# Optimization experiments

Hardware: AMD Instinct MI355X
Metric: run time of the kernel (lower is better)

The kernel has to match this reference:

```python
import math
import numpy as np
import jax
import jax.numpy as jnp
from jax import lax

D_MODEL = 1024
BATCH = 2
SEQ = 8192
DEPTH = 2

CTX_LEN = 256
GRID_W = 64
N_EVEN = (DEPTH + 1) // 2
N_ODD = DEPTH // 2

SSD_HEADS = 16
SSD_HEAD_DIM = 64
SSD_WIDTH = SSD_HEADS * SSD_HEAD_DIM
SSD_GROUPS = 2
SSD_STATE = 128
SSD_CHUNK = 128
CONV_K = 5
CONV_CH = SSD_WIDTH + 2 * SSD_GROUPS * SSD_STATE

GLA_HEADS = 4
GLA_KEY_DIM = 128
GLA_VAL_DIM = 256
GLA_K = GLA_HEADS * GLA_KEY_DIM
GLA_V = GLA_HEADS * GLA_VAL_DIM
GLA_RANK = 16
GLA_GATE_NORMALIZER = 16.0
GLA_CHUNK = 64

E_SPLITS = (SSD_WIDTH, CONV_CH, 2 * SSD_HEADS, GLA_K, GLA_K, GLA_V, GLA_V, 2 * GLA_RANK)
E_IN = SSD_WIDTH + CONV_CH + 2 * SSD_HEADS + 2 * GLA_K + 2 * GLA_V + 2 * GLA_RANK
E_MIX = SSD_WIDTH + GLA_V

ATT_HEADS = 16
ATT_KV_HEADS = 4
ATT_GROUP = ATT_HEADS // ATT_KV_HEADS
ATT_HEAD_DIM = 128
ATT_W = ATT_HEADS * ATT_HEAD_DIM
ATT_KV_W = ATT_KV_HEADS * ATT_HEAD_DIM
WINDOW = 128
ATT_BLOCK = 128
ROPE_BASE = 10000.0
ROPE_FREQS = ATT_HEAD_DIM // 4
O_IN = 2 * ATT_KV_W + 2 * ATT_W
NORM_EPS = 1e-6


def rms_norm(t, g):
    tf = t.astype(jnp.float32)
    y = tf * lax.rsqrt(jnp.mean(tf * tf, axis=-1, keepdims=True) + NORM_EPS)
    return (y * g.astype(jnp.float32)).astype(t.dtype)


def split_cols(t, sizes):
    idx = np.cumsum(np.array(sizes))[:-1].tolist()
    return jnp.split(t, idx, axis=-1)


def _flip(t):
    return jnp.flip(t, axis=1)


def adaln(cvec, w, b):
    mod = (jnp.dot(jax.nn.silu(cvec), w) + b)[:, None, :]
    return jnp.split(mod, 3, axis=-1)


def centered_dwconv(t, w, b):
    half = (w.shape[0] - 1) // 2
    out = lax.conv_general_dilated(t, w.astype(t.dtype)[:, None, :], window_strides=(1,), padding=[(half, half)],
                                   dimension_numbers=('NWC', 'WIO', 'NWC'), feature_group_count=t.shape[-1])
    return out + b.astype(t.dtype)


def ssd_scan(xs, dt, a, bm, cm, init):
    bsz, seq, _, hd = xs.shape
    T = SSD_CHUNK
    nc = seq // T
    G, R, N = SSD_GROUPS, SSD_HEADS // SSD_GROUPS, SSD_STATE
    xdt = (xs * dt[..., None]).reshape(bsz, nc, T, G, R, hd)
    cs = jnp.cumsum((dt * a).reshape(bsz, nc, T, G, R), axis=2)
    bm = bm.reshape(bsz, nc, T, G, N)
    cm = cm.reshape(bsz, nc, T, G, N)
    incl = jnp.tril(jnp.ones((T, T), bool))[:, :, None, None]
    seg = jnp.exp(jnp.where(incl, cs[:, :, :, None] - cs[:, :, None, :], -jnp.inf))
    cb = jnp.einsum('bcign,bcjgn->bcijg', cm, bm)
    y_diag = jnp.einsum('bcijg,bcijgr,bcjgrp->bcigrp', cb, seg, xdt)
    u = jnp.einsum('bctgn,bctgr,bctgrp->bcgrpn', bm, jnp.exp(cs[:, :, -1:] - cs), xdt)
    chunk_decay = jnp.exp(cs[:, :, -1])

    def step(state, inp):
        d, uc = inp
        return d[..., None, None] * state + uc, state

    final, starts = lax.scan(step, init, (jnp.moveaxis(chunk_decay, 1, 0), jnp.moveaxis(u, 1, 0)))
    starts = jnp.moveaxis(starts, 0, 1)
    y_off = jnp.einsum('bcign,bcigr,bcgrpn->bcigrp', cm, jnp.exp(cs), starts)
    return (y_diag + y_off).reshape(bsz, seq, SSD_HEADS, hd), final


def ssd_mixer(z, xbc, dt_raw, conv_w, conv_b, dt_bias, a_log, d_skip, norm_g, init):
    bsz, seq, _ = z.shape
    xbc = jax.nn.silu(centered_dwconv(xbc, conv_w, conv_b))
    xs, bm, cm = split_cols(xbc, (SSD_WIDTH, SSD_GROUPS * SSD_STATE, SSD_GROUPS * SSD_STATE))
    xs = xs.reshape(bsz, seq, SSD_HEADS, SSD_HEAD_DIM)
    bm = bm.reshape(bsz, seq, SSD_GROUPS, SSD_STATE)
    cm = cm.reshape(bsz, seq, SSD_GROUPS, SSD_STATE)
    dt = jax.nn.softplus(dt_raw.reshape(bsz, seq, 2, SSD_HEADS) + dt_bias.astype(jnp.float32))
    a = -jnp.exp(a_log.astype(jnp.float32))
    y_f, fin_f = ssd_scan(xs, dt[:, :, 0], a[0], bm, cm, init[0])
    y_b, fin_b = ssd_scan(_flip(xs), _flip(dt[:, :, 1]), a[1], _flip(bm), _flip(cm), init[1])
    y = y_f + _flip(y_b) + d_skip.astype(jnp.float32)[:, None] * xs
    gsz = SSD_WIDTH // SSD_GROUPS
    y = y.reshape(bsz, seq, SSD_GROUPS, gsz) * jax.nn.silu(z).reshape(bsz, seq, SSD_GROUPS, gsz)
    y = rms_norm(y, norm_g.reshape(SSD_GROUPS, gsz))
    return y.reshape(bsz, seq, SSD_WIDTH), (fin_f, fin_b)


def gla_scan(q, k, v, lg, init):
    bsz, seq, nh, dk = q.shape
    dv = v.shape[-1]
    T = GLA_CHUNK
    nc = seq // T
    q = q.reshape(bsz, nc, T, nh, dk) * (dk ** -0.5)
    k = k.reshape(bsz, nc, T, nh, dk)
    v = v.reshape(bsz, nc, T, nh, dv)
    cs = jnp.cumsum(lg.reshape(bsz, nc, T, nh, dk), axis=2)
    q_dec = q * jnp.exp(cs)
    att = jnp.einsum('bcihd,bcjhd->bchij', q_dec, k * jnp.exp(-cs))
    att = jnp.where(jnp.tril(jnp.ones((T, T), bool)), att, 0.0)
    o_intra = jnp.einsum('bchij,bcjhe->bcihe', att, v)
    u = jnp.einsum('bcthd,bcthe->bchde', k * jnp.exp(cs[:, :, -1:] - cs), v)
    chunk_decay = jnp.exp(cs[:, :, -1])

    def step(state, inp):
        d, uc = inp
        return d[..., None] * state + uc, state

    final, starts = lax.scan(step, init, (jnp.moveaxis(chunk_decay, 1, 0), jnp.moveaxis(u, 1, 0)))
    starts = jnp.moveaxis(starts, 0, 1)
    o_inter = jnp.einsum('bcthd,bchde->bcthe', q_dec, starts)
    return (o_intra + o_inter).reshape(bsz, seq, nh, dv), final


def gla_mixer(q, k, v, g, g_lr, gate_w, gate_b, norm_g, init):
    bsz, seq, _ = q.shape
    lr = g_lr.reshape(bsz, seq, 2, GLA_RANK)
    logits = jnp.einsum('bldr,drk->bldk', lr, gate_w.astype(jnp.float32)) + gate_b.astype(jnp.float32)
    lg = (jax.nn.log_sigmoid(logits) / GLA_GATE_NORMALIZER).reshape(bsz, seq, 2, GLA_HEADS, GLA_KEY_DIM)
    qh = q.reshape(bsz, seq, GLA_HEADS, GLA_KEY_DIM)
    kh = k.reshape(bsz, seq, GLA_HEADS, GLA_KEY_DIM)
    vh = v.reshape(bsz, seq, GLA_HEADS, GLA_VAL_DIM)
    o_f, fin_f = gla_scan(qh, kh, vh, lg[:, :, 0], init[0])
    o_b, fin_b = gla_scan(_flip(qh), _flip(kh), _flip(vh), _flip(lg[:, :, 1]), init[1])
    o = rms_norm(o_f + _flip(o_b), norm_g.reshape(GLA_HEADS, GLA_VAL_DIM)).reshape(bsz, seq, GLA_V)
    return o * jax.nn.silu(g), (fin_f, fin_b)


def even_layer(x, xc, c, c_ctx, norm_g, mod_w, mod_b, w_in, conv_w, conv_b, dt_bias, a_log, d_skip,
               ssd_norm, gla_gate_w, gla_gate_b, gla_norm, w_out, update_ctx):
    f32 = jnp.float32

    def branch_inputs(stream, cvec):
        shift, scale, gate = adaln(cvec, mod_w, mod_b)
        h = rms_norm(stream, norm_g) * (1 + scale) + shift
        return [p.astype(f32) for p in split_cols(jnp.dot(h, w_in), E_SPLITS)], gate

    def mixers(parts, ssd_init, gla_init):
        z, xbc, dt_raw, q, k, v, g, g_lr = parts
        y_ssd, ssd_fin = ssd_mixer(z, xbc, dt_raw, conv_w, conv_b, dt_bias, a_log, d_skip, ssd_norm, ssd_init)
        y_gla, gla_fin = gla_mixer(q, k, v, g, g_lr, gla_gate_w, gla_gate_b, gla_norm, gla_init)
        return jnp.concatenate([y_ssd, y_gla], axis=-1), ssd_fin, gla_fin

    bsz = x.shape[0]
    ssd0 = jnp.zeros((bsz, SSD_GROUPS, SSD_HEADS // SSD_GROUPS, SSD_HEAD_DIM, SSD_STATE), f32)
    gla0 = jnp.zeros((bsz, GLA_HEADS, GLA_KEY_DIM, GLA_VAL_DIM), f32)
    ctx_parts, ctx_gate = branch_inputs(xc, c_ctx[None])
    y_c, ssd_fin, gla_fin = mixers(ctx_parts, (ssd0, ssd0), (gla0, gla0))
    lat_parts, lat_gate = branch_inputs(x, c)
    y, _, _ = mixers(lat_parts, ssd_fin, gla_fin)
    x = x + (lat_gate * jnp.dot(y, w_out)).astype(x.dtype)
    if update_ctx:
        xc = xc + (ctx_gate * jnp.dot(y_c, w_out)).astype(xc.dtype)
    return x, xc


def axial_rope_tables(seq):
    rows = seq // GRID_W
    row = jnp.repeat(jnp.arange(rows, dtype=jnp.float32), GRID_W)
    col = jnp.tile(jnp.arange(GRID_W, dtype=jnp.float32), rows)
    inv = 1.0 / (ROPE_BASE ** (jnp.arange(ROPE_FREQS, dtype=jnp.float32) / ROPE_FREQS))
    ang = jnp.stack([row[:, None] * inv, col[:, None] * inv], axis=1)
    return jnp.cos(ang), jnp.sin(ang)


def apply_axial_rope(t, cos, sin):
    bsz, seq, nh, dh = t.shape
    t = t.reshape(bsz, seq, nh, 2, 2, ROPE_FREQS)
    t1, t2 = t[..., 0, :], t[..., 1, :]
    cs = cos[None, :, None]
    sn = sin[None, :, None]
    return jnp.stack([t1 * cs - t2 * sn, t2 * cs + t1 * sn], axis=-2).reshape(bsz, seq, nh, dh)


def _heads(t, n):
    return t.reshape(t.shape[0], t.shape[1], n, ATT_HEAD_DIM)


def band_blocks(t, nb):
    tp = jnp.pad(t, ((0, 0), (ATT_BLOCK, ATT_BLOCK), (0, 0), (0, 0)))
    tp = tp.reshape(t.shape[0], nb + 2, ATT_BLOCK, t.shape[2], t.shape[3])
    return jnp.concatenate([tp[:, :-2], tp[:, 1:-1], tp[:, 2:]], axis=2)


def band_mask(nb, seq):
    qpos = jnp.arange(nb)[:, None] * ATT_BLOCK + jnp.arange(ATT_BLOCK)[None]
    kpos = (jnp.arange(nb)[:, None] - 1) * ATT_BLOCK + jnp.arange(3 * ATT_BLOCK)[None]
    inside = (kpos >= 0) & (kpos < seq)
    return (jnp.abs(qpos[:, :, None] - kpos[:, None, :]) <= WINDOW) & inside[:, None, :]


def attend_with_sink(qb, key_sets, sink):
    scores = []
    for k, _, mask in key_sets:
        spec = 'bnqhgd,bnkhd->bnhgqk' if k.ndim == 5 else 'bnqhgd,bkhd->bnhgqk'
        s = jnp.einsum(spec, qb, k)
        if mask is not None:
            s = jnp.where(mask[None, :, None, None], s, -jnp.inf)
        scores.append(s)
    sink_l = sink.reshape(ATT_KV_HEADS, ATT_GROUP)[None, None, :, :, None, None]
    m = sink_l
    for s in scores:
        m = jnp.maximum(m, jnp.max(s, axis=-1, keepdims=True))
    denom = jnp.exp(sink_l - m)[..., 0]
    out = 0.0
    for s, (_, v, _) in zip(scores, key_sets):
        p = jnp.exp(s - m)
        denom = denom + jnp.sum(p, axis=-1)
        spec = 'bnhgqk,bnkhd->bnqhgd' if v.ndim == 5 else 'bnhgqk,bkhd->bnqhgd'
        out = out + jnp.einsum(spec, p, v)
    return out / jnp.moveaxis(denom, -1, 2)[..., None]


def odd_layer(x, xc, c, c_ctx, norm_g, mod_w, mod_b, w_in, q_norm, k_norm, sink, w_out, update_ctx):
    f32 = jnp.float32
    bsz, seq, _ = x.shape
    n_ctx = xc.shape[1]
    scale = ATT_HEAD_DIM ** -0.5
    sink = sink.astype(f32)
    c_shift, c_scale, c_gate = adaln(c_ctx[None], mod_w, mod_b)
    hc = rms_norm(xc, norm_g) * (1 + c_scale) + c_shift
    k_c, v_c = split_cols(jnp.dot(hc, w_in[:, :2 * ATT_KV_W]), (ATT_KV_W, ATT_KV_W))
    k_c = rms_norm(_heads(k_c, ATT_KV_HEADS), k_norm).astype(f32)
    v_c = _heads(v_c, ATT_KV_HEADS).astype(f32)
    shift, mscale, gate = adaln(c, mod_w, mod_b)
    h = rms_norm(x, norm_g) * (1 + mscale) + shift
    k, v, q, g = split_cols(jnp.dot(h, w_in), (ATT_KV_W, ATT_KV_W, ATT_W, ATT_W))
    cos, sin = axial_rope_tables(seq)
    q = apply_axial_rope(rms_norm(_heads(q, ATT_HEADS), q_norm).astype(f32), cos, sin)
    k = apply_axial_rope(rms_norm(_heads(k, ATT_KV_HEADS), k_norm).astype(f32), cos, sin)
    v = _heads(v, ATT_KV_HEADS).astype(f32)
    nb = seq // ATT_BLOCK
    qb = (q * scale).reshape(bsz, nb, ATT_BLOCK, ATT_KV_HEADS, ATT_GROUP, ATT_HEAD_DIM)
    o = attend_with_sink(qb, [(band_blocks(k, nb), band_blocks(v, nb), band_mask(nb, seq)), (k_c, v_c, None)], sink)
    o = o.reshape(bsz, seq, ATT_W) * jax.nn.silu(g.astype(f32))
    x = x + (gate * jnp.dot(o, w_out)).astype(x.dtype)
    if update_ctx:
        q_c, g_c = split_cols(jnp.dot(hc, w_in[:, 2 * ATT_KV_W:]), (ATT_W, ATT_W))
        q_c = rms_norm(_heads(q_c, ATT_HEADS), q_norm).astype(f32) * scale
        o_c = attend_with_sink(q_c.reshape(bsz, 1, n_ctx, ATT_KV_HEADS, ATT_GROUP, ATT_HEAD_DIM), [(k_c, v_c, None)], sink)
        o_c = o_c.reshape(bsz, n_ctx, ATT_W) * jax.nn.silu(g_c.astype(f32))
        xc = xc + (c_gate * jnp.dot(o_c, w_out)).astype(xc.dtype)
    return x, xc


def setup_inputs(seed: int = 0) -> dict:
    key = jax.random.key(seed)
    keys = list(jax.random.split(key, 32))
    f32 = jnp.float32

    def normal(shape, s):
        return jax.random.normal(keys.pop(), shape, f32) * s

    def gain(shape):
        return 1.0 + normal(shape, 0.02)

    E, O, D = N_EVEN, N_ODD, D_MODEL
    dt0 = jnp.exp(jax.random.uniform(keys.pop(), (E, 2, SSD_HEADS), f32, math.log(1e-3), math.log(1e-1)))
    a_log = jnp.log(jax.random.uniform(keys.pop(), (E, 2, SSD_HEADS), f32, 1.0, 16.0))
    return {
        'x': normal((BATCH, SEQ, D), 1.0),
        'c': normal((BATCH, D), 1.0),
        'ctx': normal((BATCH, CTX_LEN, D), 1.0),
        'c_ctx': normal((D,), 1.0),
        'e_norm': gain((E, D)),
        'e_mod_w': normal((E, D, 3 * D), 0.5 * D ** -0.5),
        'e_mod_b': normal((E, 3 * D), 0.02),
        'e_w_in': normal((E, D, E_IN), D ** -0.5),
        'e_conv_w': normal((E, CONV_K, CONV_CH), CONV_K ** -0.5),
        'e_conv_b': normal((E, CONV_CH), 0.02),
        'e_dt_bias': dt0 + jnp.log(-jnp.expm1(-dt0)),
        'e_a_log': a_log,
        'e_d_skip': gain((E, SSD_HEADS)),
        'e_ssd_norm': gain((E, SSD_WIDTH)),
        'e_gla_gate_w': normal((E, 2, GLA_RANK, GLA_K), GLA_RANK ** -0.5),
        'e_gla_gate_b': normal((E, 2, GLA_K), 0.1),
        'e_gla_norm': gain((E, GLA_V)),
        'e_w_out': normal((E, E_MIX, D), E_MIX ** -0.5),
        'o_norm': gain((O, D)),
        'o_mod_w': normal((O, D, 3 * D), 0.5 * D ** -0.5),
        'o_mod_b': normal((O, 3 * D), 0.02),
        'o_w_in': normal((O, D, O_IN), D ** -0.5),
        'o_q_norm': gain((O, ATT_HEAD_DIM)),
        'o_k_norm': gain((O, ATT_HEAD_DIM)),
        'o_sink': normal((O, ATT_HEADS), 0.5),
        'o_w_out': normal((O, ATT_W, D), ATT_W ** -0.5),
    }


def reference(x, c, ctx, c_ctx, e_norm, e_mod_w, e_mod_b, e_w_in, e_conv_w, e_conv_b, e_dt_bias, e_a_log,
              e_d_skip, e_ssd_norm, e_gla_gate_w, e_gla_gate_b, e_gla_norm, e_w_out, o_norm, o_mod_w, o_mod_b,
              o_w_in, o_q_norm, o_k_norm, o_sink, o_w_out):
    xc = ctx
    for i in range(DEPTH):
        update_ctx = i < DEPTH - 1
        j = i // 2
        if i % 2 == 0:
            x, xc = even_layer(x, xc, c, c_ctx, e_norm[j], e_mod_w[j], e_mod_b[j], e_w_in[j], e_conv_w[j],
                               e_conv_b[j], e_dt_bias[j], e_a_log[j], e_d_skip[j], e_ssd_norm[j],
                               e_gla_gate_w[j], e_gla_gate_b[j], e_gla_norm[j], e_w_out[j], update_ctx)
        else:
            x, xc = odd_layer(x, xc, c, c_ctx, o_norm[j], o_mod_w[j], o_mod_b[j], o_w_in[j], o_q_norm[j],
                              o_k_norm[j], o_sink[j], o_w_out[j], update_ctx)
    return x
```

## Files before the change

### kernel.hip

```cpp
#include <hip/hip_runtime.h>
#include <hip/hip_cooperative_groups.h>
#include <stdint.h>
#include <math.h>
#include <cstdio>
namespace cg = cooperative_groups;
#ifndef PROBE_SKIP
#define PROBE_SKIP 0
#endif
#ifndef PROBE_MASK
#define PROBE_MASK 0u
#endif

typedef unsigned short bf16_t;
#define DEV __device__ __forceinline__

DEV float bf2f(bf16_t v) { return __uint_as_float(((unsigned)v) << 16); }
typedef float f32x2_t __attribute__((ext_vector_type(2))); typedef __bf16 bf16x2_t __attribute__((ext_vector_type(2)));
DEV unsigned pk2(float lo, float hi) { const f32x2_t v = {lo, hi}; const bf16x2_t b = __builtin_convertvector(v, bf16x2_t); return __builtin_bit_cast(unsigned, b); }
DEV bf16_t f2bf(float f) { return (bf16_t)(pk2(f, 0.f) & 0xffffu); }
DEV float fexp(float x) { return __builtin_amdgcn_exp2f(x * 1.4426950408889634f); }
DEV float siluf(float x) { return x / (1.f + fexp(-x)); }
DEV float silu_fast(float x) { return x * __builtin_amdgcn_rcpf(1.f + fexp(-x)); }
DEV float softplusf(float x) { return x > 20.f ? x : log1pf(fexp(x)); }
DEV float logsigmoidf(float x) { return fminf(x, 0.f) - log1pf(fexp(-fabsf(x))); }

constexpr int D = 1024, NB = 2, SEQ = 8192, CTXL = 256;
constexpr int ML = NB * SEQ;
constexpr int MC = NB * CTXL;
constexpr int MA = ML + MC;
constexpr int NCH = MA / 128;
constexpr int E_IN = 5696, O_IN = 5120, E_INP = 5888;
constexpr float EPS = 1e-6f;

constexpr size_t MiB = 1u << 20;
constexpr int CW_CSQ = 8192;
constexpr size_t WS_CTL = 0;
constexpr size_t WS_SSQ1 = 64 * 1024;
constexpr size_t WS_CB = 160 * 1024;
constexpr size_t WS_MOD = 1 * MiB;
constexpr size_t WS_ROPE = 1 * MiB + 128 * 1024;
constexpr size_t WS_SDEC = 1 * MiB + 256 * 1024;
constexpr size_t WS_GDEC = 1 * MiB + 384 * 1024;
constexpr size_t WS_W1T = 2 * MiB;
constexpr size_t WS_W2T = 14 * MiB;
constexpr size_t WS_W3T = 18 * MiB;
constexpr size_t WS_W4T = 28 * MiB;
constexpr size_t WS_Y0 = 32 * MiB;
constexpr size_t WS_Q0 = 98 * MiB;
constexpr size_t WS_K0 = WS_Q0 + 16 * MiB + 512 * 1024;
constexpr size_t WS_V0 = 131 * MiB;
constexpr size_t WS_DTLR = 164 * MiB;
constexpr size_t WS_XC1 = 168 * MiB + 512 * 1024;
constexpr size_t WS_XBC = 171 * MiB;
constexpr size_t WS_STATE = 171 * MiB;
constexpr size_t WS_TAIL = 237 * MiB;
constexpr size_t WS_H1 = 98 * MiB;
constexpr size_t WS_K1 = 131 * MiB;
constexpr size_t WS_V1 = 147 * MiB + 512 * 1024;
constexpr size_t WS_Q1 = 32 * MiB;
constexpr size_t WS_G1 = 171 * MiB;

DEV int row_vec(int row) { return row < ML ? (row / SEQ) : 2; }

namespace pg8 {
constexpr int O_IN_ = 5120;
#define PG8_LAS __attribute__((address_space(3)))
typedef unsigned short bf16_t;
typedef short bf16x8 __attribute__((ext_vector_type(8)));
typedef float f32x4 __attribute__((ext_vector_type(4)));
typedef unsigned u32x4 __attribute__((ext_vector_type(4)));
constexpr int BM = 256, BK = 64, HALF = 128, HTB = HALF * BK * 2  , STAGE_BYTES = 8 * HTB, NXCD = 8, WGM = 8;

__host__ __device__ __forceinline__ int lds_byte(int r, int c) { const int st = (r >> 4) * 2 + (c >> 5), rr = r & 15, cc = c & 31, ob = rr * 64 + cc * 2; return st * 1024 + (ob ^ (((ob >> 9) & 1) << 5)); }
__host__ __device__ __forceinline__ void stage_rc(int b, int& R, int& C) { const int st = b / 1024, sb = b % 1024, swz = sb ^ (((sb >> 9) & 1) << 5); R = (st >> 1) * 16 + swz / 64; C = (st & 1) * 32 + (swz % 64) / 2; }
__host__ __device__ __forceinline__ int perm32(int rho) { const int n = rho >> 4, i = rho & 15; return 8 * (i >> 2) + 4 * n + (i & 3); }

struct Unit { int pm, pn; };
struct Gemm { const bf16_t* A; const bf16_t* Bt; int M, N, K; };

struct StaticOrder {
    int nM, nN, nwg, G, c;
    __host__ __device__ __forceinline__ void init(int M, int N, int G_, int c_) { nM = M / BM; nN = N / BM; nwg = nM * nN; G = G_; c = c_; }
    __host__ __device__ __forceinline__ bool next(int i, Unit& u) const {
        const long L = (long)i * G + c; if (L >= nwg) return false;
        int wgid = (int)L; { const int q = nwg / NXCD, r = nwg % NXCD, xcd = wgid % NXCD, off = wgid / NXCD; wgid = (xcd < r ? xcd * (q + 1) : r * (q + 1) + (xcd - r) * q) + off; }
        const int nig = WGM * nN, gid = wgid / nig, fm = gid * WGM, gsz = (nM - fm) < WGM ? (nM - fm) : WGM;
        u.pm = fm + ((wgid % nig) % gsz); u.pn = (wgid % nig) / gsz; return true;
    }
    __device__ __forceinline__ void a_ready(const Unit&) const {}
    __device__ __forceinline__ void done(const Unit&) const {}
};
__device__ __forceinline__ unsigned cvt_pk_bf16(float lo, float hi) { unsigned r; asm volatile("v_cvt_pk_bf16_f32 %0, %1, %2" : "=v"(r) : "v"(lo), "v"(hi)); return r; }
__device__ __forceinline__ float silu_e(float x) { return x * __builtin_amdgcn_rcpf(1.f + fexp(-x)); }

__device__ __forceinline__ void store_unit_bf16(const f32x4 (&acc)[2][2][4][2], bf16_t* base, int ld, int colt, bool act, const Unit& u, int wr, int wc, int fr, int fq) {
    const int row0 = u.pm * BM + wr * 64 + fr; const int col0 = colt + wc * 32 + 8 * fq;
#pragma unroll
    for (int ai = 0; ai < 2; ++ai)
#pragma unroll
        for (int m = 0; m < 4; ++m) { bf16_t* rowp = base + (size_t)(row0 + ai * HALF + m * 16) * ld + col0;
#pragma unroll
            for (int bj = 0; bj < 2; ++bj) { f32x4 v0 = acc[ai][bj][m][0], v1 = acc[ai][bj][m][1];
                if (act) { v0 = (f32x4){silu_e(v0[0]), silu_e(v0[1]), silu_e(v0[2]), silu_e(v0[3])}; v1 = (f32x4){silu_e(v1[0]), silu_e(v1[1]), silu_e(v1[2]), silu_e(v1[3])}; }
                u32x4 w; w.x = cvt_pk_bf16(v0[0], v0[1]); w.y = cvt_pk_bf16(v0[2], v0[3]); w.z = cvt_pk_bf16(v1[0], v1[1]); w.w = cvt_pk_bf16(v1[2], v1[3]);
                *(u32x4*)(rowp + bj * HALF) = w; } }
}
struct EpiProj0 {
    static constexpr bool PERM = true, AFTER_DRAIN = false;
    bf16_t *Y0, *XBC, *Q0, *K0, *V0; float* DTLR;
    __device__ __forceinline__ void operator()(const f32x4 (&acc)[2][2][4][2], const Unit& u, int wr, int wc, int fr, int fq) const {
        const int pn = u.pn;
        if (pn == 22) {
            if (wc < 2) { const int row0 = u.pm * BM + wr * 64 + fr;
#pragma unroll
                for (int ai = 0; ai < 2; ++ai)
#pragma unroll
                    for (int m = 0; m < 4; ++m) { float* rp = DTLR + (size_t)(row0 + ai * HALF + m * 16) * 64 + wc * 32 + 8 * fq; *(f32x4*)rp = acc[ai][0][m][0]; *(f32x4*)(rp + 4) = acc[ai][0][m][1]; } }
            return;
        }
        bf16_t* base; int ld, colt; bool act = false;
        if (pn < 8) { base = Y0; ld = 2048; colt = pn * 256; act = true; }
        else if (pn < 14) { base = XBC; ld = 1536; colt = (pn - 8) * 256; }
        else if (pn < 16) { base = Q0; ld = 512; colt = (pn - 14) * 256; }
        else if (pn < 18) { base = K0; ld = 512; colt = (pn - 16) * 256; }
        else { base = V0; ld = 1024; colt = (pn - 18) * 256; }
        store_unit_bf16(acc, base, ld, colt, act, u, wr, wc, fr, fq);
    }
};
struct EpiProj1 {
    static constexpr bool PERM = true, AFTER_DRAIN = false;
    bf16_t *K1, *V1, *Q1, *G1; const float *qn, *kn, *rope; PG8_LAS float* part; const float *ssq1, *cb;
    __device__ __forceinline__ void operator()(const f32x4 (&acc_)[2][2][4][2], const Unit& u, int wr, int wc, int fr, int fq) const {
        const int pn = u.pn; bf16_t* base; int ld, colt; bool act = false;
        f32x4 acc[2][2][4][2];
        { const float* cbp = cb + ((u.pm * BM) / 8192) * O_IN_ + pn * BM + wc * 32 + 8 * fq; f32x4 cbv[2][2];
#pragma unroll
          for (int bj = 0; bj < 2; ++bj)
#pragma unroll
              for (int n = 0; n < 2; ++n) cbv[bj][n] = *(const f32x4*)(cbp + bj * HALF + 4 * n);
#pragma unroll
          for (int ai = 0; ai < 2; ++ai)
#pragma unroll
              for (int m = 0; m < 4; ++m) { const float rs_ = __builtin_amdgcn_rsqf(ssq1[u.pm * BM + ai * HALF + wr * 64 + m * 16 + fr] * (1.f / 1024.f) + 1e-6f);
#pragma unroll
                  for (int bj = 0; bj < 2; ++bj)
#pragma unroll
                      for (int n = 0; n < 2; ++n) acc[ai][bj][m][n] = acc_[ai][bj][m][n] * rs_ + cbv[bj][n]; } }
        if (pn < 2) { base = K1; ld = 512; colt = pn * 256; }
        else if (pn < 4) { base = V1; ld = 512; colt = (pn - 2) * 256; }
        else if (pn < 12) { base = Q1; ld = 2048; colt = (pn - 4) * 256; }
        else { base = G1; ld = 2048; colt = (pn - 12) * 256; act = true; }
        const bool isk = pn < 2, isq = pn >= 4 && pn < 12;
        if (!(isk || isq)) { store_unit_bf16(acc, base, ld, colt, act, u, wr, wc, fr, fq); return; }
#pragma unroll
        for (int ai = 0; ai < 2; ++ai)
#pragma unroll
            for (int m = 0; m < 4; ++m)
#pragma unroll
                for (int bj = 0; bj < 2; ++bj) { const f32x4 x0 = acc[ai][bj][m][0], x1 = acc[ai][bj][m][1];
                    float s = (x0[0] * x0[0] + x0[1] * x0[1]) + (x0[2] * x0[2] + x0[3] * x0[3]) + (x1[0] * x1[0] + x1[1] * x1[1]) + (x1[2] * x1[2] + x1[3] * x1[3]);
                    s += __shfl_xor(s, 16); s += __shfl_xor(s, 32);
                    if (fq == 0) part[(ai * HALF + wr * 64 + m * 16 + fr) * 8 + bj * 4 + wc] = s; }
        asm volatile("s_waitcnt lgkmcnt(0)" ::: "memory"); __builtin_amdgcn_s_barrier(); asm volatile("" ::: "memory");
        const int a = wc >> 1, f0 = 16 * (wc & 1) + 4 * fq;
        const float* gn = (isq ? qn : kn) + a * 64 + f0;
        const f32x4 g0 = *(const f32x4*)gn, g1 = *(const f32x4*)(gn + 32);
        const float osc = isq ? 0.08838834764831845f * 1.4426950408889634f : 1.f;
        const int col0 = colt + wc * 32 + 8 * fq;
        f32x4 w_[2][2][4][2];
#pragma unroll
        for (int ai = 0; ai < 2; ++ai)
#pragma unroll
            for (int bj = 0; bj < 2; ++bj)
#pragma unroll
                for (int m = 0; m < 4; ++m) { w_[ai][bj][m][0] = acc[ai][bj][m][0]; w_[ai][bj][m][1] = acc[ai][bj][m][1]; }
#pragma unroll 1
        for (int m = 0; m < 4; ++m) {
#pragma unroll
            for (int ai = 0; ai < 2; ++ai) { const int rowl = ai * HALF + wr * 64 + m * 16 + fr, row = u.pm * BM + rowl, t = row & 8191, pos = a ? (t & 63) : (t >> 6);
                const f32x4 cs = *(const f32x4*)(rope + pos * 32 + f0), sn = *(const f32x4*)(rope + 4096 + pos * 32 + f0);
                bf16_t* rowp = base + (size_t)row * ld + col0;
#pragma unroll
                for (int bj = 0; bj < 2; ++bj) { const f32x4 p4 = *(const PG8_LAS f32x4*)(part + rowl * 8 + bj * 4);
                    const float rstd = __builtin_amdgcn_rsqf(((p4[0] + p4[1]) + (p4[2] + p4[3])) * (1.f / 128.f) + 1e-6f) * osc;
                    const f32x4 t1 = w_[ai][bj][0][0] * g0 * rstd, t2 = w_[ai][bj][0][1] * g1 * rstd;
                    const f32x4 o1 = t1 * cs - t2 * sn, o2 = t2 * cs + t1 * sn;
                    u32x4 w; w.x = cvt_pk_bf16(o1[0], o1[1]); w.y = cvt_pk_bf16(o1[2], o1[3]); w.z = cvt_pk_bf16(o2[0], o2[1]); w.w = cvt_pk_bf16(o2[2], o2[3]);
                    *(u32x4*)(rowp + bj * HALF) = w; } }
#pragma unroll
            for (int ai = 0; ai < 2; ++ai)
#pragma unroll
                for (int bj = 0; bj < 2; ++bj)
#pragma unroll
                    for (int n = 0; n < 2; ++n) { w_[ai][bj][0][n] = w_[ai][bj][1][n]; w_[ai][bj][1][n] = w_[ai][bj][2][n]; w_[ai][bj][2][n] = w_[ai][bj][3][n]; }
        }
    }
};
struct EpiResid {
    static constexpr bool PERM = false, AFTER_DRAIN = false;
    const float* res; float* out; const float* mod; bool do_store;
    __device__ __forceinline__ void operator()(const f32x4 (&acc)[2][2][4][2], const Unit& u, int wr, int wc, int fr, int fq) const {
        const int b = (u.pm * BM) / 8192; const float* gate = mod + b * 3072 + 2048;
        const int col0 = u.pn * BM + wc * 32 + 4 * fq;
        f32x4 gv[2][2];
#pragma unroll
        for (int bj = 0; bj < 2; ++bj)
#pragma unroll
            for (int n = 0; n < 2; ++n) gv[bj][n] = *(const f32x4*)(gate + col0 + bj * HALF + n * 16);
#pragma unroll
        for (int ai = 0; ai < 2; ++ai)
#pragma unroll
            for (int m = 0; m < 4; ++m) { const size_t off = (size_t)(u.pm * BM + ai * HALF + wr * 64 + m * 16 + fr) * 1024 + col0;
#pragma unroll
                for (int bj = 0; bj < 2; ++bj)
#pragma unroll
                    for (int n = 0; n < 2; ++n) { const f32x4 r = *(const f32x4*)(res + off + bj * HALF + n * 16); const f32x4 ov_ = r + gv[bj][n] * acc[ai][bj][m][n]; if (do_store) *(f32x4*)(out + off + bj * HALF + n * 16) = ov_; } }
    }
};
struct EpiResidH {
    static constexpr bool PERM = true, AFTER_DRAIN = false;
    const float* res; float* out; const float* mod0; const float* g1; const float* mod1; bf16_t* H; float* ssq1;
    __device__ __forceinline__ void operator()(const f32x4 (&acc)[2][2][4][2], const Unit& u, int wr, int wc, int fr, int fq) const {
        const int b = (u.pm * BM) / 8192; const float* gate = mod0 + b * 3072 + 2048; const float* sc1 = mod1 + b * 3072 + 1024;
        const int col0 = u.pn * BM + wc * 32 + 8 * fq;
        f32x4 gv[2][2], gs[2][2];
#pragma unroll
        for (int bj = 0; bj < 2; ++bj)
#pragma unroll
            for (int n = 0; n < 2; ++n) { const int c = col0 + bj * HALF + 4 * n; gv[bj][n] = *(const f32x4*)(gate + c); gs[bj][n] = *(const f32x4*)(g1 + c) * (*(const f32x4*)(sc1 + c) + 1.f); }
#pragma unroll
        for (int ai = 0; ai < 2; ++ai)
#pragma unroll
            for (int m = 0; m < 4; ++m) { const int row = u.pm * BM + ai * HALF + wr * 64 + m * 16 + fr; const size_t off = (size_t)row * 1024 + col0; float ss = 0.f;
#pragma unroll
                for (int bj = 0; bj < 2; ++bj) { const f32x4 x0 = *(const f32x4*)(res + off + bj * HALF) + gv[bj][0] * acc[ai][bj][m][0], x1 = *(const f32x4*)(res + off + bj * HALF + 4) + gv[bj][1] * acc[ai][bj][m][1];
                    *(f32x4*)(out + off + bj * HALF) = x0; *(f32x4*)(out + off + bj * HALF + 4) = x1;
                    ss += (x0[0] * x0[0] + x0[1] * x0[1]) + (x0[2] * x0[2] + x0[3] * x0[3]) + (x1[0] * x1[0] + x1[1] * x1[1]) + (x1[2] * x1[2] + x1[3] * x1[3]);
                    const f32x4 h0 = x0 * gs[bj][0], h1 = x1 * gs[bj][1];
                    u32x4 w; w.x = cvt_pk_bf16(h0[0], h0[1]); w.y = cvt_pk_bf16(h0[2], h0[3]); w.z = cvt_pk_bf16(h1[0], h1[1]); w.w = cvt_pk_bf16(h1[2], h1[3]);
                    *(u32x4*)(H + off + bj * HALF) = w; }
                ss += __shfl_xor(ss, 16); ss += __shfl_xor(ss, 32);
                if (fq == 0) atomicAdd(ssq1 + row, ss); }
    }
};
template <class Epi, class Sched, bool ALIGN_EPI = false, bool SP2 = false, bool RS = false>
__device__ __forceinline__ void gemm_phase(PG8_LAS unsigned char* lds, const Gemm g, const Sched& S, const Epi& E, const PG8_LAS float* rs = nullptr) {
    const int tid = threadIdx.x, wid = __builtin_amdgcn_readfirstlane(tid >> 6), lane = tid & 63, wr = wid >> 2, wc = wid & 3, fr = lane & 15, fq = lane >> 4;
    const int K = g.K, nt = K / BK;
    unsigned voffA[2], voffB[2];
#pragma unroll
    for (int i = 0; i < 2; ++i) { int R, C; stage_rc(tid * 16 + i * 8192, R, C); const int Rb = Epi::PERM ? ((R & ~31) + perm32(R & 31)) : R;
        voffA[i] = (unsigned)(R * K + C) * 2u; voffB[i] = (unsigned)(Rb * K + C) * 2u; }
    const size_t kstep = (size_t)(BK * 2);
    const size_t hstep = (size_t)HALF * K * 2;
    const size_t tstep = 2 * hstep;
    const unsigned ldsw = (unsigned)wid * 1024u;
    const int aoff = lds_byte(wr * 64 + fr, fq * 8), boff = lds_byte(wc * 32 + fr, fq * 8);
#define PG8_SA(b, h) (((b) * 2 + (h)) * HTB)
#define PG8_SB(b, h) ((4 + (b) * 2 + (h)) * HTB)
#define PG8_STAGE(bufoff, gbase, voff) do { _Pragma("unroll") for (int _i = 0; _i < 2; ++_i) \
        __builtin_amdgcn_global_load_lds((const unsigned*)((const char*)(gbase) + (voff)[_i]), (PG8_LAS unsigned*)(lds + (bufoff) + ldsw + _i * 8192), 16, 0, 0); } while (0)
#define PG8_LDA(dst, b, h) do { _Pragma("unroll") for (int m = 0; m < 4; ++m) _Pragma("unroll") for (int k = 0; k < 2; ++k) dst[m][k] = *(const PG8_LAS bf16x8*)(lds + PG8_SA(b, h) + aoff + m * 2048 + k * 1024); } while (0)
#define PG8_LDB(dst, b, h) do { _Pragma("unroll") for (int n = 0; n < 2; ++n) _Pragma("unroll") for (int k = 0; k < 2; ++k) dst[n][k] = *(const PG8_LAS bf16x8*)(lds + PG8_SB(b, h) + boff + n * 2048 + k * 1024); } while (0)
#define PG8_MMA(ai, bj, At, Bt) do { __builtin_amdgcn_s_setprio(1); _Pragma("unroll") for (int m = 0; m < 4; ++m) _Pragma("unroll") for (int n = 0; n < 2; ++n) _Pragma("unroll") for (int k = 0; k < 2; ++k) \
        acc[ai][bj][m][n] = __builtin_amdgcn_mfma_f32_16x16x32_bf16(Bt[n][k], At[m][k], acc[ai][bj][m][n], 0, 0, 0); __builtin_amdgcn_s_setprio(0); } while (0)
#define PG8_WAIT_V(n) asm volatile("s_waitcnt vmcnt(" #n ")" ::: "memory")
#define PG8_WAIT_L(n) asm volatile("s_waitcnt lgkmcnt(" #n ")" ::: "memory")
#define PG8_BAR __builtin_amdgcn_s_barrier()
#define PG8_SCHED __builtin_amdgcn_sched_barrier(0)
    Unit cur, nxt; int ui = 0;
    if (!S.next(0, cur)) return;
    f32x4 acc[2][2][4][2];
#pragma unroll
    for (int a = 0; a < 2; ++a)
#pragma unroll
        for (int b = 0; b < 2; ++b)
#pragma unroll
            for (int m = 0; m < 4; ++m)
#pragma unroll
                for (int n = 0; n < 2; ++n) acc[a][b][m][n] = (f32x4){0.f, 0.f, 0.f, 0.f};
    bf16x8 At[4][2], B0[2][2], B1[2][2];
    const char* cA = (const char*)g.A + (size_t)cur.pm * tstep; const char* cB = (const char*)g.Bt + (size_t)cur.pn * tstep;
    S.a_ready(cur);
    if constexpr (SP2) {
        PG8_STAGE(PG8_SB(0, 0), cB, voffB); PG8_STAGE(PG8_SB(0, 1), cB + hstep, voffB); PG8_STAGE(PG8_SA(0, 0), cA, voffA); PG8_STAGE(PG8_SA(0, 1), cA + hstep, voffA);
        if (wr == 1) PG8_BAR;
        PG8_WAIT_V(2); PG8_BAR;
        PG8_STAGE(PG8_SB(1, 0), cB + kstep, voffB); PG8_STAGE(PG8_SA(1, 0), cA + kstep, voffA); PG8_STAGE(PG8_SB(1, 1), cB + hstep + kstep, voffB);
        PG8_WAIT_V(6); PG8_BAR;
    } else {
        PG8_STAGE(PG8_SB(0, 0), cB, voffB); PG8_STAGE(PG8_SA(0, 0), cA, voffA); PG8_STAGE(PG8_SB(0, 1), cB + hstep, voffB); PG8_STAGE(PG8_SA(0, 1), cA + hstep, voffA);
        if (wr == 1) PG8_BAR;
        PG8_WAIT_V(4); PG8_BAR;
        PG8_STAGE(PG8_SB(1, 0), cB + kstep, voffB); PG8_STAGE(PG8_SA(1, 0), cA + kstep, voffA); PG8_STAGE(PG8_SB(1, 1), cB + hstep + kstep, voffB);
        PG8_WAIT_V(6); PG8_BAR;
    }
    for (;;) {
        const bool has_next = S.next(ui + 1, nxt);
        const char* nA = has_next ? (const char*)g.A + (size_t)nxt.pm * tstep : cA; const char* nB = has_next ? (const char*)g.Bt + (size_t)nxt.pn * tstep : cB;
        for (int t = 0; t < nt; t += 2) {
            if constexpr (RS) { if (t == 8 || t == 16) { const int sel = (t == 16);
#pragma unroll
                for (int ai = 0; ai < 2; ++ai)
#pragma unroll
                    for (int m = 0; m < 4; ++m) { const float sc = rs[(ai * HALF + wr * 64 + m * 16 + fr) * 2 + sel];
#pragma unroll
                        for (int bj = 0; bj < 2; ++bj)
#pragma unroll
                            for (int n = 0; n < 2; ++n) acc[ai][bj][m][n] = acc[ai][bj][m][n] * sc; } } }
            const bool last = (t == nt - 2);
            const char* a1 = cA + (size_t)(t + 1) * kstep;
            const char* a2 = last ? nA : cA + (size_t)(t + 2) * kstep; const char* b2 = last ? nB : cB + (size_t)(t + 2) * kstep;
            const char* a3 = a2 + kstep; const char* b3 = b2 + kstep;
            if (last && has_next) S.a_ready(nxt);
            if constexpr (SP2) {
            PG8_LDB(B0, 0, 0); PG8_LDB(B1, 0, 1); PG8_SCHED; PG8_LDA(At, 0, 0); PG8_STAGE(PG8_SA(1, 1), a1 + hstep, voffA);
            PG8_WAIT_V(8); PG8_WAIT_L(0); PG8_BAR; PG8_MMA(0, 0, At, B0); PG8_MMA(0, 1, At, B1); PG8_BAR; PG8_SCHED;
            PG8_LDA(At, 0, 1); PG8_STAGE(PG8_SB(0, 0), b2, voffB); PG8_STAGE(PG8_SB(0, 1), b2 + hstep, voffB); PG8_STAGE(PG8_SA(0, 0), a2, voffA);
            PG8_WAIT_V(8); PG8_WAIT_L(0); PG8_BAR; PG8_MMA(1, 0, At, B0); PG8_MMA(1, 1, At, B1); PG8_BAR; PG8_SCHED;
            PG8_LDB(B0, 1, 0); PG8_LDB(B1, 1, 1); PG8_SCHED; PG8_LDA(At, 1, 0); PG8_STAGE(PG8_SA(0, 1), a2 + hstep, voffA);
            PG8_WAIT_V(8); PG8_WAIT_L(0); PG8_BAR; PG8_MMA(0, 0, At, B0); PG8_MMA(0, 1, At, B1); PG8_BAR; PG8_SCHED;
            PG8_LDA(At, 1, 1); PG8_STAGE(PG8_SB(1, 0), b3, voffB); PG8_STAGE(PG8_SB(1, 1), b3 + hstep, voffB); PG8_STAGE(PG8_SA(1, 0), a3, voffA);
            PG8_WAIT_V(8); PG8_WAIT_L(0); PG8_BAR; PG8_MMA(1, 0, At, B0); PG8_MMA(1, 1, At, B1); PG8_BAR; PG8_SCHED;
            } else {
            PG8_LDB(B0, 0, 0); PG8_SCHED; PG8_LDA(At, 0, 0); PG8_STAGE(PG8_SA(1, 1), a1 + hstep, voffA);
            PG8_WAIT_L(8); PG8_BAR; PG8_WAIT_L(0); PG8_MMA(0, 0, At, B0); PG8_BAR; PG8_SCHED;
            PG8_LDB(B1, 0, 1); PG8_STAGE(PG8_SB(0, 0), b2, voffB);
            PG8_BAR; PG8_WAIT_L(0); PG8_MMA(0, 1, At, B1); PG8_BAR;
            PG8_LDA(At, 0, 1); PG8_STAGE(PG8_SA(0, 0), a2, voffA);
            PG8_BAR; PG8_WAIT_L(0); PG8_MMA(1, 0, At, B0); PG8_BAR; PG8_SCHED;
            PG8_STAGE(PG8_SB(0, 1), b2 + hstep, voffB);
            PG8_WAIT_V(6); PG8_BAR; PG8_MMA(1, 1, At, B1); PG8_BAR;
            PG8_LDB(B0, 1, 0); PG8_SCHED; PG8_LDA(At, 1, 0); PG8_STAGE(PG8_SA(0, 1), a2 + hstep, voffA);
            PG8_WAIT_L(8); PG8_BAR; PG8_WAIT_L(0); PG8_MMA(0, 0, At, B0); PG8_BAR; PG8_SCHED;
            PG8_LDB(B1, 1, 1); PG8_STAGE(PG8_SB(1, 0), b3, voffB);
            PG8_BAR; PG8_WAIT_L(0); PG8_MMA(0, 1, At, B1); PG8_BAR;
            PG8_LDA(At, 1, 1); PG8_STAGE(PG8_SA(1, 0), a3, voffA);
            PG8_BAR; PG8_WAIT_L(0); PG8_MMA(1, 0, At, B0); PG8_BAR; PG8_SCHED;
            PG8_STAGE(PG8_SB(1, 1), b3 + hstep, voffB);
            PG8_WAIT_V(6); PG8_BAR; PG8_MMA(1, 1, At, B1); PG8_BAR;
            }
        }
        if constexpr (ALIGN_EPI) { if (wr == 0) PG8_BAR; }
        if constexpr (!Epi::AFTER_DRAIN) { E(acc, cur, wr, wc, fr, fq); S.done(cur); }
        if (!has_next) break;
#pragma unroll
        for (int a = 0; a < 2; ++a)
#pragma unroll
            for (int b = 0; b < 2; ++b)
#pragma unroll
                for (int m = 0; m < 4; ++m)
#pragma unroll
                    for (int n = 0; n < 2; ++n) acc[a][b][m][n] = (f32x4){0.f, 0.f, 0.f, 0.f};
        cur = nxt; cA = nA; cB = nB; ++ui;
        if constexpr (ALIGN_EPI) { if (wr == 1) PG8_BAR; }
    }
    PG8_WAIT_V(0);
    if constexpr (!ALIGN_EPI) { if (wr == 0) PG8_BAR; }
    PG8_BAR;
    if constexpr (Epi::AFTER_DRAIN) { E.fused(acc, cur, wr, wc, fr, fq, lds, wid, lane); S.done(cur); }
#undef PG8_SA
#undef PG8_SB
#undef PG8_STAGE
#undef PG8_LDA
#undef PG8_LDB
#undef PG8_MMA
#undef PG8_WAIT_V
#undef PG8_WAIT_L
#undef PG8_BAR
#undef PG8_SCHED
}
}
#define LAS __attribute__((address_space(3)))
typedef unsigned v4u __attribute__((ext_vector_type(4)));
typedef float f32x4 __attribute__((ext_vector_type(4)));
typedef short bf16x8 __attribute__((ext_vector_type(8)));
#define LDS_WAIT() asm volatile("s_waitcnt lgkmcnt(0)" ::: "memory")
constexpr int NWAVES = 8;
constexpr int LDS_BYTES = 147456;
constexpr int MISC_OFF = 147456 - 128;

struct Params { const float* in[26]; float* out; unsigned char* ws; int ph_lo, ph_hi, rep, pad; };

DEV int virt_block() { const int G = (int)gridDim.x, b = (int)blockIdx.x; return (G % 8 == 0) ? (b % 8) * (G / 8) + b / 8 : b; }
DEV float wave_sum(float v) {
#pragma unroll
  for (int o = 1; o < 64; o <<= 1) v += __shfl_xor(v, o);
  return v;
}

DEV int w1_dest_row(int n) {
  if (n < 1024) return n;
  if (n < 2560) return 2048 + (n - 1024);
  if (n < 2592) return 5632 + (n - 2560);
  if (n < 3104) return 3584 + (n - 2592);
  if (n < 3616) return 4096 + (n - 3104);
  if (n < 4640) return 4608 + (n - 3616);
  if (n < 5664) return 1024 + (n - 4640);
  return n;
}
DEV int qk_pos(int d) { const int a = d >> 6, s = (d >> 5) & 1, f = d & 31; return 32 * (2 * a + (f >> 4)) + 8 * ((f >> 2) & 3) + 4 * s + (f & 3); }
DEV void transpose_item(const float* W, int K, int N, int k0, int n0, bf16_t* WT, int drow0, LAS float* scr, int lane, int headbase = -1, const float* kscale = nullptr, const float* shv = nullptr, float* cb = nullptr) {
  { float wv_[32];
#pragma unroll
    for (int i = 0; i < 32; ++i) { const int kk = 2 * i + (lane >> 5); wv_[i] = W[(size_t)(k0 + kk) * N + n0 + (lane & 31)]; }
#pragma unroll
    for (int i = 0; i < 32; ++i) { const int kk = 2 * i + (lane >> 5); scr[kk * 33 + (lane & 31)] = wv_[i]; } }
  LDS_WAIT(); asm volatile("" ::: "memory");
  if (cb) {
    const int nn = lane & 31, hf = lane >> 5; float s0 = 0.f, s1 = 0.f, s2 = 0.f;
#pragma unroll 8
    for (int i = 0; i < 32; ++i) { const float w = scr[(hf * 32 + i) * 33 + nn]; const int k = k0 + hf * 32 + i; s0 += shv[k] * w; s1 += shv[3072 + k] * w; s2 += shv[6144 + k] * w; }
    s0 += __shfl_xor(s0, 32); s1 += __shfl_xor(s1, 32); s2 += __shfl_xor(s2, 32);
    if (hf == 0) { const int drow = headbase >= 0 ? headbase + qk_pos((n0 & 127) + nn) : drow0 + nn; atomicAdd(cb + drow, s0); atomicAdd(cb + N + drow, s1); atomicAdd(cb + 2 * N + drow, s2); } }
  const int c = lane & 7;
#pragma unroll
  for (int j = 0; j < 4; ++j) { const int n = (lane >> 3) + 8 * j; const LAS float* s = scr + (8 * c) * 33 + n;
    f32x4 k0s = {1.f, 1.f, 1.f, 1.f}, k1s = k0s; if (kscale) { k0s = *(const f32x4*)(kscale + k0 + 8 * c); k1s = *(const f32x4*)(kscale + k0 + 8 * c + 4); }
    v4u o; o.x = pk2(s[0 * 33] * k0s.x, s[1 * 33] * k0s.y); o.y = pk2(s[2 * 33] * k0s.z, s[3 * 33] * k0s.w); o.z = pk2(s[4 * 33] * k1s.x, s[5 * 33] * k1s.y); o.w = pk2(s[6 * 33] * k1s.z, s[7 * 33] * k1s.w);
    const int drow = headbase >= 0 ? headbase + qk_pos((n0 & 127) + n) : drow0 + n;
    *(v4u*)(WT + (size_t)drow * K + k0 + 8 * c) = o; }
  LDS_WAIT(); asm volatile("" ::: "memory");
}
DEV void prologue_phase(const Params& p, LAS unsigned char* lds) {
  const int tid = threadIdx.x, lane = tid & 63, wave = tid >> 6;
  unsigned char* ws = p.ws;
  float* MOD = (float*)(ws + WS_MOD);
  {
    LAS float* sc = (LAS float*)lds;
    LAS float* part = (LAS float*)(lds + 12288);
    for (int i = tid; i < 3072; i += 512) { const int v = i >> 10, k = i & 1023; const float cv = v < 2 ? p.in[1][v * 1024 + k] : p.in[3][k]; sc[i] = siluf(cv); }
    __syncthreads();
    for (int task = blockIdx.x; task < 192; task += gridDim.x) {
      const int l = task / 96, n0 = (task % 96) * 32; const float* w = l ? p.in[19] : p.in[5]; const float* bb = l ? p.in[20] : p.in[6];
      const int col = tid & 31, ks = tid >> 5;
      float a0 = 0.f, a1 = 0.f, a2 = 0.f;
#pragma unroll 64
      for (int k = ks * 64; k < ks * 64 + 64; ++k) { const float wv = w[(size_t)k * 3072 + n0 + col]; a0 += sc[k] * wv; a1 += sc[1024 + k] * wv; a2 += sc[2048 + k] * wv; }
      part[(ks * 3 + 0) * 32 + col] = a0; part[(ks * 3 + 1) * 32 + col] = a1; part[(ks * 3 + 2) * 32 + col] = a2;
      __syncthreads();
      if (tid < 96) { const int v = tid >> 5; float s = bb[n0 + col];
#pragma unroll
        for (int q = 0; q < 16; ++q) s += part[(q * 3 + v) * 32 + col];
        MOD[(l * 3 + v) * 3072 + n0 + col] = s; }
      __syncthreads();
    }
  }
  if (blockIdx.x == gridDim.x - 1) { float* rope = (float*)(ws + WS_ROPE);
    for (int idx = tid; idx < 4096; idx += 512) { const int pos = idx >> 5, f = idx & 31; const float inv = 1.0f / powf(10000.f, (float)f / 32.f); const float ang = (float)pos * inv; rope[idx] = cosf(ang); rope[4096 + idx] = sinf(ang); } }
  { v4u* z = (v4u*)(ws + WS_W1T + (size_t)E_IN * 1024 * 2); const v4u zero = {0u, 0u, 0u, 0u};
    for (int i = blockIdx.x * 512 + tid; i < (E_INP - E_IN) * 1024 * 2 / 16; i += gridDim.x * 512) z[i] = zero; }
  __syncthreads();
  {
    LAS float* scr = (LAS float*)(lds + wave * 16384);
    const int gw = blockIdx.x * NWAVES + wave, NGW = gridDim.x * NWAVES;
    constexpr int I1 = 16 * 178;
    const int nfree = (NGW > 192 * NWAVES) ? NGW - 192 * NWAVES : 0;
    for (int it = gw; it < I1; it = (it < NGW && nfree > 0 && gw >= 192 * NWAVES) ? NGW + (gw - 192 * NWAVES) : ((nfree > 0 && gw >= 192 * NWAVES) ? it + nfree : (nfree > 0 ? I1 : it + NGW))) {
      const int kb = it / 178, nb = it % 178; transpose_item(p.in[7], 1024, E_IN, 64 * kb, 32 * nb, (bf16_t*)(ws + WS_W1T), w1_dest_row(32 * nb), scr, lane); }
  }
}
DEV void late_weights(const Params& p, LAS unsigned char* lds, int vblock, int nvblocks) {
  const int lane = threadIdx.x & 63, wave = threadIdx.x >> 6; unsigned char* ws = p.ws;
  LAS float* scr = (LAS float*)(lds + wave * 16384);
  constexpr int I2 = 32 * 32, I3 = 16 * 160, I4 = 32 * 32;
  for (int it = vblock * NWAVES + wave; it < I2 + I3 + I4; it += nvblocks * NWAVES) {
    int r = it;
    if (r < I2) { const int kb = r / 32, nb = r % 32; transpose_item(p.in[17], 2048, 1024, 64 * kb, 32 * nb, (bf16_t*)(ws + WS_W2T), 32 * nb, scr, lane, -1, kb < 16 ? p.in[13] : nullptr); continue; }
    r -= I2;
    if (r < I3) { const int kb = r / 160, nb = r % 160, n0 = 32 * nb; const bool qk = n0 < 512 || (n0 >= 1024 && n0 < 3072);
      transpose_item(p.in[21], 1024, O_IN, 64 * kb, n0, (bf16_t*)(ws + WS_W3T), n0, scr, lane, qk ? (n0 & ~127) : -1, nullptr, (const float*)(ws + WS_MOD) + 3 * 3072, (float*)(ws + WS_CB)); continue; } r -= I3;
    { const int kb = r / 32, nb = r % 32; transpose_item(p.in[25], 2048, 1024, 64 * kb, 32 * nb, (bf16_t*)(ws + WS_W4T), 32 * nb, scr, lane); }
  }
}
DEV void prep_phase(const float* xlat, const float* xctx, const float* g, const float* mod, bf16_t* H) {
  const int lane = threadIdx.x & 63, wave = threadIdx.x >> 6, NW = gridDim.x * NWAVES;
  for (int row = blockIdx.x * NWAVES + wave; row < MA; row += 2 * NW) {
    const int row2 = row + NW; const bool has2 = row2 < MA;
    const float* s0 = row < ML ? xlat + (size_t)row * D : xctx + (size_t)(row - ML) * D;
    const float* s1 = has2 ? (row2 < ML ? xlat + (size_t)row2 * D : xctx + (size_t)(row2 - ML) * D) : s0;
    f32x4 v0[4], v1[4]; float ss0 = 0.f, ss1 = 0.f;
#pragma unroll
    for (int j = 0; j < 4; ++j) { v0[j] = *(const f32x4*)(s0 + 4 * lane + 256 * j); v1[j] = *(const f32x4*)(s1 + 4 * lane + 256 * j); }
#pragma unroll
    for (int j = 0; j < 4; ++j) { ss0 += (v0[j].x * v0[j].x + v0[j].y * v0[j].y) + (v0[j].z * v0[j].z + v0[j].w * v0[j].w); ss1 += (v1[j].x * v1[j].x + v1[j].y * v1[j].y) + (v1[j].z * v1[j].z + v1[j].w * v1[j].w); }
#pragma unroll
    for (int o = 1; o < 64; o <<= 1) { ss0 += __shfl_xor(ss0, o); ss1 += __shfl_xor(ss1, o); }
    const float r0 = rsqrtf(ss0 * (1.f / D) + EPS), r1 = rsqrtf(ss1 * (1.f / D) + EPS);
    const float* m0 = mod + row_vec(row) * 3072; const float* m1 = mod + row_vec(has2 ? row2 : row) * 3072;
#pragma unroll
    for (int j = 0; j < 4; ++j) { const int k = 4 * lane + 256 * j; const f32x4 gg = *(const f32x4*)(g + k);
      { const f32x4 sc = *(const f32x4*)(m0 + 1024 + k), sh = *(const f32x4*)(m0 + k); const f32x4 o = v0[j] * r0 * gg * (sc + 1.f) + sh;
        *(unsigned long long*)(H + (size_t)row * D + k) = (unsigned long long)pk2(o.x, o.y) | ((unsigned long long)pk2(o.z, o.w) << 32); }
      if (has2) { const f32x4 sc = *(const f32x4*)(m1 + 1024 + k), sh = *(const f32x4*)(m1 + k); const f32x4 o = v1[j] * r1 * gg * (sc + 1.f) + sh;
        *(unsigned long long*)(H + (size_t)row2 * D + k) = (unsigned long long)pk2(o.x, o.y) | ((unsigned long long)pk2(o.z, o.w) << 32); } }
  }
}
template <class F> DEV void small_gemm(const bf16_t* A, int lda, const bf16_t* Bt, int ldb, int K, int Mrows, int Ncols, F f) {
  const int lane = threadIdx.x & 63, wid = threadIdx.x >> 6, mt = wid >> 2, nt = wid & 3, r = lane & 15, q = lane >> 4;
  const int ntn = Ncols / 64, ntasks = (Mrows / 32) * ntn;
  for (int task = blockIdx.x; task < ntasks; task += gridDim.x) {
    const int row0 = (task / ntn) * 32 + mt * 16, col0 = (task % ntn) * 64 + nt * 16;
    const bf16_t* ap = A + (size_t)(row0 + r) * lda + 8 * q; const bf16_t* bp = Bt + (size_t)(col0 + r) * ldb + 8 * q;
    f32x4 acc = {0.f, 0.f, 0.f, 0.f};
#pragma unroll 8
    for (int k = 0; k < K; k += 32) { const bf16x8 a = *(const bf16x8*)(ap + k), b = *(const bf16x8*)(bp + k); acc = __builtin_amdgcn_mfma_f32_16x16x32_bf16(a, b, acc, 0, 0, 0); }
#pragma unroll
    for (int j = 0; j < 4; ++j) f(row0 + q * 4 + j, col0 + r, acc[j]);
  }
}

template <class F> DEV void small_gemm_splitk(const bf16_t* A, int lda, const bf16_t* Bt, int ldb, int K, int Mrows, int Ncols, LAS unsigned char* lds, float* rowsum  , const float* ssq  , F f) {
  const int tid = threadIdx.x, lane = tid & 63, wid = tid >> 6, r = lane & 15, q = lane >> 4;
  LAS float* red = (LAS float*)lds;
  const int ntn = Ncols / 64, ntasks = (Mrows / 32) * ntn, kw = K / 8;
  for (int task = virt_block(); task < ntasks; task += gridDim.x) {
    const int row0 = (task / ntn) * 32, col0 = (task % ntn) * 64;
    asm volatile("s_waitcnt vmcnt(0)" ::: "memory");
    const bf16_t* ap = A + (size_t)(row0 + r) * lda + wid * kw + 8 * q; const bf16_t* bp = Bt + (size_t)(col0 + r) * ldb + wid * kw + 8 * q;
    f32x4 acc[2][4];
#pragma unroll
    for (int mt = 0; mt < 2; ++mt)
#pragma unroll
      for (int nt = 0; nt < 4; ++nt) acc[mt][nt] = (f32x4){0.f, 0.f, 0.f, 0.f};
#pragma unroll 4
    for (int k = 0; k < kw; k += 32) {
      bf16x8 a[2], b[4];
#pragma unroll
      for (int mt = 0; mt < 2; ++mt) a[mt] = *(const bf16x8*)(ap + (size_t)(16 * mt) * lda + k);
#pragma unroll
      for (int nt = 0; nt < 4; ++nt) b[nt] = *(const bf16x8*)(bp + (size_t)(16 * nt) * ldb + k);
#pragma unroll
      for (int mt = 0; mt < 2; ++mt)
#pragma unroll
        for (int nt = 0; nt < 4; ++nt) acc[mt][nt] = __builtin_amdgcn_mfma_f32_16x16x32_bf16(a[mt], b[nt], acc[mt][nt], 0, 0, 0);
    }
    __syncthreads();
#pragma unroll
    for (int mt = 0; mt < 2; ++mt)
#pragma unroll
      for (int nt = 0; nt < 4; ++nt)
#pragma unroll
        for (int j = 0; j < 4; ++j) { const int rl = 16 * mt + 4 * q + j; float sc = 1.f;
          if (ssq && wid < 4) { const float* sp = ssq + ((size_t)(row0 + rl) * 2 + (wid >> 1)) * 2; sc = rsqrtf((sp[0] + sp[1]) * (1.f / 512.f) + EPS); }
          red[wid * 2048 + rl * 64 + 16 * nt + r] = acc[mt][nt][j] * sc; }
    __syncthreads();
#pragma unroll
    for (int o = 0; o < 4; ++o) { const int e = tid + 512 * o; float s = 0.f;
#pragma unroll
      for (int w = 0; w < 8; ++w) s += red[w * 2048 + e];
      float rv = f(row0 + (e >> 6), col0 + (e & 63), s, __shfl_xor(s, 1));
      if (rowsum) { rv = wave_sum(rv); if (lane == 0) atomicAdd(rowsum + row0 + (e >> 6), rv); } }
  }
}

DEV void qknorm_phase(bf16_t* Q1, bf16_t* K1, const float* qn, const float* kn, const float* rope, bool wr) {
  const int lane = threadIdx.x & 63, wave = threadIdx.x >> 6, hl = lane >> 4, d0 = (lane & 15) * 8;
  const float scale = 0.08838834764831845f * 1.4426950408889634f;
  float gq[8], gk[8];
#pragma unroll
  for (int e = 0; e < 8; ++e) { gq[e] = qn[d0 + e] * scale; gk[e] = kn[d0 + e]; }
  const int ax = d0 >> 6, sgn = (d0 >> 5) & 1, f0 = d0 & 31;
  for (int row = blockIdx.x * NWAVES + wave; row < MA; row += gridDim.x * NWAVES) {
    const bool lat = row < ML;
    v4u raw[5];
    raw[0] = *(const v4u*)(K1 + (size_t)row * 512 + hl * 128 + d0);
    if (lat) {
#pragma unroll
      for (int g = 0; g < 4; ++g) raw[1 + g] = *(const v4u*)(Q1 + (size_t)row * 2048 + (g * 4 + hl) * 128 + d0);
    }
    float cs[8], sn[8];
    if (lat) { const int t = row % SEQ, pos = ax ? (t & 63) : (t >> 6);
      const f32x4 c0 = *(const f32x4*)(rope + pos * 32 + f0), c1 = *(const f32x4*)(rope + pos * 32 + f0 + 4), s0 = *(const f32x4*)(rope + 4096 + pos * 32 + f0), s1 = *(const f32x4*)(rope + 4096 + pos * 32 + f0 + 4);
      cs[0] = c0.x; cs[1] = c0.y; cs[2] = c0.z; cs[3] = c0.w; cs[4] = c1.x; cs[5] = c1.y; cs[6] = c1.z; cs[7] = c1.w;
      sn[0] = s0.x; sn[1] = s0.y; sn[2] = s0.z; sn[3] = s0.w; sn[4] = s1.x; sn[5] = s1.y; sn[6] = s1.z; sn[7] = s1.w; }
    const int ng = lat ? 5 : 1;
#pragma unroll
    for (int g = 0; g < 5; ++g) {
      if (g < ng) {
        const v4u rv = raw[g];
        float v[8] = {__uint_as_float(rv.x << 16), __uint_as_float(rv.x & 0xffff0000u), __uint_as_float(rv.y << 16), __uint_as_float(rv.y & 0xffff0000u), __uint_as_float(rv.z << 16), __uint_as_float(rv.z & 0xffff0000u), __uint_as_float(rv.w << 16), __uint_as_float(rv.w & 0xffff0000u)};
        float ss = 0.f;
#pragma unroll
        for (int e = 0; e < 8; ++e) ss += v[e] * v[e];
        ss += __shfl_xor(ss, 1); ss += __shfl_xor(ss, 2); ss += __shfl_xor(ss, 4); ss += __shfl_xor(ss, 8);
        const float rstd = rsqrtf(ss * (1.f / 128.f) + EPS);
#pragma unroll
        for (int e = 0; e < 8; ++e) v[e] *= rstd * (g == 0 ? gk[e] : gq[e]);
        if (lat) {
#pragma unroll
          for (int e = 0; e < 8; ++e) { const float o = __shfl_xor(v[e], 4); v[e] = sgn ? (v[e] * cs[e] + o * sn[e]) : (v[e] * cs[e] - o * sn[e]); }
        }
        v4u ov; ov.x = pk2(v[0], v[1]); ov.y = pk2(v[2], v[3]); ov.z = pk2(v[4], v[5]); ov.w = pk2(v[6], v[7]);
        if (wr) { if (g == 0) *(v4u*)(K1 + (size_t)row * 512 + hl * 128 + d0) = ov; else *(v4u*)(Q1 + (size_t)row * 2048 + ((g - 1) * 4 + hl) * 128 + d0) = ov; }
      }
    }
  }
}
typedef short s16x4 __attribute__((ext_vector_type(4)));
DEV s16x4 tr_read(const LAS bf16_t* p) { return __builtin_bit_cast(s16x4, __builtin_amdgcn_ds_read_tr16_b64_v4i16((LAS s16x4*)p)); }
DEV void attn_phase(bf16_t* Q1, const bf16_t* K1, const bf16_t* V1, const bf16_t* G1, const float* sink, const float* qn, const float* kn, LAS unsigned char* lds, bool wr) {
  constexpr int KP = 136, VP = 144;
  LAS bf16_t* Ks = (LAS bf16_t*)lds;
  LAS bf16_t* Vs = (LAS bf16_t*)(lds + 2 * 64 * KP * 2);
  LAS float* dsc = (LAS float*)(lds + 2 * 64 * KP * 2 + 2 * 64 * VP * 2);
  const int tid = threadIdx.x, lane = tid & 63, wid = tid >> 6, r = lane & 15, Qd = lane >> 4;
  float mb;
  { float a = fmaxf(fabsf(qn[lane]), fabsf(qn[64 + lane])), b = fmaxf(fabsf(kn[lane]), fabsf(kn[64 + lane]));
#pragma unroll
    for (int o = 1; o < 64; o <<= 1) { a = fmaxf(a, __shfl_xor(a, o)); b = fmaxf(b, __shfl_xor(b, o)); }
    mb = a * b * 11.313708498984761f * 1.4426950408889634f; }
  const int skey = tid >> 4, sch = tid & 15;
  float gk[8];
  { const int dA = ((sch >> 2) >> 1) * 64 + 16 * ((sch >> 2) & 1) + 4 * (sch & 3); const f32x4 ga = *(const f32x4*)(kn + dA), gb_ = *(const f32x4*)(kn + dA + 32);
    gk[0] = ga.x; gk[1] = ga.y; gk[2] = ga.z; gk[3] = ga.w; gk[4] = gb_.x; gk[5] = gb_.y; gk[6] = gb_.z; gk[7] = gb_.w; }
  int task = virt_block(); if (task >= 1024) return;
  int b, kvh, qt, hq, qoff, tlo, nband, ntile; size_t qrow0;
  bf16x8 qf[2][4]; v4u kreg[2], vreg[2];
#define SET_TASK(tk) do { b = (tk) >> 9; kvh = ((tk) >> 7) & 3; qt = (tk) & 127; hq = kvh * 4 + (wid >> 1); qoff = (wid & 1) * 32; qrow0 = (size_t)b * SEQ + qt * 64 + qoff; \
    tlo = (2 - qt) > 0 ? (2 - qt) : 0; { const int thi_ = (129 - qt) < 4 ? (129 - qt) : 4; nband = thi_ - tlo + 1; } ntile = nband + 4; } while (0)
#define LOAD_Q() do { _Pragma("unroll") for (int m_ = 0; m_ < 2; ++m_) _Pragma("unroll") for (int ks_ = 0; ks_ < 4; ++ks_) qf[m_][ks_] = *(const bf16x8*)(Q1 + (qrow0 + 16 * m_ + r) * 2048 + hq * 128 + ks_ * 32 + 8 * Qd); } while (0)
#define TILE_ROW0(i) ((i) < nband ? (size_t)b * SEQ + (size_t)(qt - 2 + tlo + (i)) * 64 : (size_t)ML + b * CTXL + ((i) - nband) * 64)
#define LOAD_TILE(i) do { const size_t r0_ = TILE_ROW0(i); _Pragma("unroll") for (int h_ = 0; h_ < 2; ++h_) { const size_t go_ = (r0_ + skey + 32 * h_) * 512 + kvh * 128 + sch * 8; kreg[h_] = *(const v4u*)(K1 + go_); vreg[h_] = *(const v4u*)(V1 + go_); } } while (0)
#define STORE_TILE(buf, ti) do { const bool ctx_ = (ti) >= nband; _Pragma("unroll") for (int h_ = 0; h_ < 2; ++h_) { v4u kw_ = kreg[h_]; \
      if (ctx_) { float v_[8] = {__uint_as_float(kw_.x << 16), __uint_as_float(kw_.x & 0xffff0000u), __uint_as_float(kw_.y << 16), __uint_as_float(kw_.y & 0xffff0000u), __uint_as_float(kw_.z << 16), __uint_as_float(kw_.z & 0xffff0000u), __uint_as_float(kw_.w << 16), __uint_as_float(kw_.w & 0xffff0000u)}; \
        float ss_ = 0.f; _Pragma("unroll") for (int e_ = 0; e_ < 8; ++e_) ss_ += v_[e_] * v_[e_]; \
        ss_ += __shfl_xor(ss_, 1); ss_ += __shfl_xor(ss_, 2); ss_ += __shfl_xor(ss_, 4); ss_ += __shfl_xor(ss_, 8); \
        const float rs_ = rsqrtf(ss_ * (1.f / 128.f) + EPS); _Pragma("unroll") for (int e_ = 0; e_ < 8; ++e_) v_[e_] *= rs_ * gk[e_]; \
        kw_.x = pk2(v_[0], v_[1]); kw_.y = pk2(v_[2], v_[3]); kw_.z = pk2(v_[4], v_[5]); kw_.w = pk2(v_[6], v_[7]); } \
      *(LAS v4u*)(Ks + (buf) * 64 * KP + (skey + 32 * h_) * KP + sch * 8) = kw_; *(LAS v4u*)(Vs + (buf) * 64 * VP + (skey + 32 * h_) * VP + sch * 8) = vreg[h_]; } } while (0)
  SET_TASK(task); LOAD_Q(); LOAD_TILE(0);
  for (;;) {
    __syncthreads();
    STORE_TILE(0, 0);
    __syncthreads();
    f32x4 o[2][8];
#pragma unroll
    for (int m = 0; m < 2; ++m)
#pragma unroll
      for (int n = 0; n < 8; ++n) o[m][n] = (f32x4){0.f, 0.f, 0.f, 0.f};
    float lsum[2] = {0.f, 0.f};
    for (int i = 0; i < ntile; ++i) {
      const int buf = i & 1;
      if (i + 1 < ntile) LOAD_TILE(i + 1);
      const int mtype = (i < nband) ? ((tlo + i) == 0 ? 1 : ((tlo + i) == 4 ? 2 : 0)) : 0;
      const LAS bf16_t* Kb = Ks + buf * 64 * KP; const LAS bf16_t* Vb = Vs + buf * 64 * VP;
      f32x4 s[4][2];
#pragma unroll
      for (int t = 0; t < 4; ++t) { s[t][0] = (f32x4){-mb, -mb, -mb, -mb}; s[t][1] = (f32x4){-mb, -mb, -mb, -mb}; }
      {
        bf16x8 kA[2], kB[2];
#define LDK(dst, g_) do { _Pragma("unroll") for (int q_ = 0; q_ < 2; ++q_) dst[q_] = *(const LAS bf16x8*)(Kb + (16 * (((g_) & 1) * 2 + q_) + r) * KP + ((g_) >> 1) * 32 + 8 * Qd); } while (0)
#define MMK(src_, g_) do { _Pragma("unroll") for (int q_ = 0; q_ < 2; ++q_) { const int t_ = ((g_) & 1) * 2 + q_, ks_ = (g_) >> 1; s[t_][0] = __builtin_amdgcn_mfma_f32_16x16x32_bf16(src_[q_], qf[0][ks_], s[t_][0], 0, 0, 0); s[t_][1] = __builtin_amdgcn_mfma_f32_16x16x32_bf16(src_[q_], qf[1][ks_], s[t_][1], 0, 0, 0); } } while (0)
        LDK(kA, 0); LDK(kB, 1); __builtin_amdgcn_sched_barrier(0);
        MMK(kA, 0); __builtin_amdgcn_sched_barrier(0); LDK(kA, 2); __builtin_amdgcn_sched_barrier(0);
        MMK(kB, 1); __builtin_amdgcn_sched_barrier(0); LDK(kB, 3); __builtin_amdgcn_sched_barrier(0);
        MMK(kA, 2); __builtin_amdgcn_sched_barrier(0); LDK(kA, 4); __builtin_amdgcn_sched_barrier(0);
        MMK(kB, 3); __builtin_amdgcn_sched_barrier(0); LDK(kB, 5); __builtin_amdgcn_sched_barrier(0);
        MMK(kA, 4); __builtin_amdgcn_sched_barrier(0); LDK(kA, 6); __builtin_amdgcn_sched_barrier(0);
        MMK(kB, 5); __builtin_amdgcn_sched_barrier(0); LDK(kB, 7); __builtin_amdgcn_sched_barrier(0);
        MMK(kA, 6); __builtin_amdgcn_sched_barrier(0);
        MMK(kB, 7); __builtin_amdgcn_sched_barrier(0);
#undef LDK
#undef MMK
      }
      bf16x8 pa[2][2];
#define EXP_BLOCK(MT) do { _Pragma("unroll") for (int m = 0; m < 2; ++m) { const int qi = qoff + 16 * m + r; \
        _Pragma("unroll") for (int t = 0; t < 4; ++t) { float pv[4]; \
          _Pragma("unroll") for (int j = 0; j < 4; ++j) { const int kj = 16 * t + 4 * Qd + j; float pj = __builtin_amdgcn_exp2f(s[t][m][j]); \
            if (MT == 1) pj = (kj >= qi) ? pj : 0.f; else if (MT == 2) pj = (kj <= qi) ? pj : 0.f; \
            pv[j] = pj; lsum[m] += pj; } \
          const unsigned w0 = pk2(pv[0], pv[1]), w1 = pk2(pv[2], pv[3]); \
          pa[m][t >> 1][(t & 1) * 4 + 0] = (short)(w0 & 0xffff); pa[m][t >> 1][(t & 1) * 4 + 1] = (short)(w0 >> 16); \
          pa[m][t >> 1][(t & 1) * 4 + 2] = (short)(w1 & 0xffff); pa[m][t >> 1][(t & 1) * 4 + 3] = (short)(w1 >> 16); } } } while (0)
      if (mtype == 0) EXP_BLOCK(0); else if (mtype == 1) EXP_BLOCK(1); else EXP_BLOCK(2);
#undef EXP_BLOCK
      {
        bf16x8 vA[4], vB[4];
#define LDV(dst, g_) do { _Pragma("unroll") for (int q_ = 0; q_ < 4; ++q_) { const int k2_ = (g_) >> 1, n_ = ((g_) & 1) * 4 + q_; \
          const s16x4 lo = tr_read(Vb + (32 * k2_ + 4 * Qd + (r >> 2)) * VP + 16 * n_ + 4 * (r & 3)); const s16x4 hi = tr_read(Vb + (32 * k2_ + 16 + 4 * Qd + (r >> 2)) * VP + 16 * n_ + 4 * (r & 3)); \
          dst[q_] = (bf16x8){lo[0], lo[1], lo[2], lo[3], hi[0], hi[1], hi[2], hi[3]}; } } while (0)
#define MMV(src_, g_) do { _Pragma("unroll") for (int q_ = 0; q_ < 4; ++q_) { const int k2_ = (g_) >> 1, n_ = ((g_) & 1) * 4 + q_; \
          o[0][n_] = __builtin_amdgcn_mfma_f32_16x16x32_bf16(pa[0][k2_], src_[q_], o[0][n_], 0, 0, 0); o[1][n_] = __builtin_amdgcn_mfma_f32_16x16x32_bf16(pa[1][k2_], src_[q_], o[1][n_], 0, 0, 0); } } while (0)
        LDV(vA, 0); LDV(vB, 1); __builtin_amdgcn_sched_barrier(0);
        MMV(vA, 0); __builtin_amdgcn_sched_barrier(0); LDV(vA, 2); __builtin_amdgcn_sched_barrier(0);
        MMV(vB, 1); __builtin_amdgcn_sched_barrier(0); LDV(vB, 3); __builtin_amdgcn_sched_barrier(0);
        MMV(vA, 2); __builtin_amdgcn_sched_barrier(0);
        MMV(vB, 3); __builtin_amdgcn_sched_barrier(0);
#undef LDV
#undef MMV
      }
      if (i + 1 < ntile) STORE_TILE(buf ^ 1, i + 1);
      __syncthreads();
    }
    const int hq_c = hq; const size_t qrow0_c = qrow0;
    const int ntask = task + (int)gridDim.x; const bool more = ntask < 1024;
    if (more) { SET_TASK(ntask); LOAD_Q(); LOAD_TILE(0); }
    const float sk = __builtin_amdgcn_exp2f(sink[hq_c] * 1.4426950408889634f - mb);
#pragma unroll
    for (int m = 0; m < 2; ++m) { float l = lsum[m]; l += __shfl_xor(l, 16); l += __shfl_xor(l, 32); if (Qd == 0) dsc[wid * 32 + 16 * m + r] = 1.f / (l + sk); }
    LDS_WAIT(); asm volatile("" ::: "memory");
    { LAS bf16_t* stg = (LAS bf16_t*)lds + wid * 32 * 136;
#pragma unroll
      for (int m = 0; m < 2; ++m)
#pragma unroll
        for (int j = 0; j < 4; ++j) { const float inv = dsc[wid * 32 + 16 * m + 4 * Qd + j];
#pragma unroll
          for (int n = 0; n < 8; ++n) stg[(16 * m + 4 * Qd + j) * 136 + 16 * n + r] = f2bf(o[m][n][j] * inv); }
      LDS_WAIT(); asm volatile("" ::: "memory");
#pragma unroll
      for (int q = 0; q < 8; ++q) { const int c = lane + 64 * q, rowl = c >> 4, ch = c & 15; const size_t go = (qrow0_c + rowl) * 2048 + hq_c * 128 + ch * 8;
        const v4u ov = *(const LAS v4u*)(stg + rowl * 136 + ch * 8), gv = *(const v4u*)(G1 + go);
        v4u w; w.x = pk2(__uint_as_float(ov.x << 16) * __uint_as_float(gv.x << 16), __uint_as_float(ov.x & 0xffff0000u) * __uint_as_float(gv.x & 0xffff0000u));
        w.y = pk2(__uint_as_float(ov.y << 16) * __uint_as_float(gv.y << 16), __uint_as_float(ov.y & 0xffff0000u) * __uint_as_float(gv.y & 0xffff0000u));
        w.z = pk2(__uint_as_float(ov.z << 16) * __uint_as_float(gv.z << 16), __uint_as_float(ov.z & 0xffff0000u) * __uint_as_float(gv.z & 0xffff0000u));
        w.w = pk2(__uint_as_float(ov.w << 16) * __uint_as_float(gv.w << 16), __uint_as_float(ov.w & 0xffff0000u) * __uint_as_float(gv.w & 0xffff0000u));
        if (wr) *(v4u*)(Q1 + go) = w; }
      LDS_WAIT(); asm volatile("" ::: "memory"); }
    if (!more) break;
    task = ntask;
  }
#undef TILE_ROW0
#undef LOAD_TILE
#undef STORE_TILE
#undef SET_TASK
#undef LOAD_Q
}

constexpr size_t DO_SDT = 50 * MiB, DO_SCS = 53 * MiB;
constexpr size_t WS_SSQ = 237 * MiB;
DEV unsigned short bfbits(float f) { return f2bf(f); }
DEV void ssd_prep_phase(const bf16_t* XBC, const float* cw, const float* cb, bf16_t* XC, const float* DTLR, const float* dt_bias, const float* a_log, float* SDT, float* SCS, float* SDEC) {
  const int gtid = blockIdx.x * 512 + threadIdx.x, gth = gridDim.x * 512;
  for (int it = gtid; it < (MA / 32) * 192; it += gth) {
    const int rg = it / 192, c8 = (it % 192) * 8, row0 = rg * 32;
    int t0, len;
    if (row0 < ML) { t0 = row0 % SEQ; len = SEQ; } else { t0 = (row0 - ML) % CTXL; len = CTXL; }
    float w[5][8], bias[8];
#pragma unroll
    for (int k = 0; k < 5; ++k) { const f32x4 w0 = *(const f32x4*)(cw + k * 1536 + c8), w1 = *(const f32x4*)(cw + k * 1536 + c8 + 4);
      w[k][0] = w0.x; w[k][1] = w0.y; w[k][2] = w0.z; w[k][3] = w0.w; w[k][4] = w1.x; w[k][5] = w1.y; w[k][6] = w1.z; w[k][7] = w1.w; }
    { const f32x4 b0 = *(const f32x4*)(cb + c8), b1 = *(const f32x4*)(cb + c8 + 4); bias[0] = b0.x; bias[1] = b0.y; bias[2] = b0.z; bias[3] = b0.w; bias[4] = b1.x; bias[5] = b1.y; bias[6] = b1.z; bias[7] = b1.w; }
    const v4u zero4 = {0u, 0u, 0u, 0u};
#pragma unroll 1
    for (int hf = 0; hf < 2; ++hf) {
    v4u xr[20];
#pragma unroll
    for (int q = 0; q < 20; ++q) { const int tt = t0 + 16 * hf - 2 + q; xr[q] = (tt >= 0 && tt < len) ? *(const v4u*)(XBC + (size_t)(row0 + 16 * hf - 2 + q) * 1536 + c8) : zero4; }
    v4u win[4] = {xr[0], xr[1], xr[2], xr[3]};
#pragma unroll
    for (int i0 = 0; i0 < 16; ++i0) { const int i = 16 * hf + i0;
      const v4u nx = xr[i0 + 4];
      float acc[8];
#pragma unroll
      for (int e = 0; e < 8; ++e) acc[e] = bias[e];
#define CONV_TAP(k, xv) do { acc[0] += w[k][0] * __uint_as_float((xv).x << 16); acc[1] += w[k][1] * __uint_as_float((xv).x & 0xffff0000u); acc[2] += w[k][2] * __uint_as_float((xv).y << 16); acc[3] += w[k][3] * __uint_as_float((xv).y & 0xffff0000u); \
        acc[4] += w[k][4] * __uint_as_float((xv).z << 16); acc[5] += w[k][5] * __uint_as_float((xv).z & 0xffff0000u); acc[6] += w[k][6] * __uint_as_float((xv).w << 16); acc[7] += w[k][7] * __uint_as_float((xv).w & 0xffff0000u); } while (0)
      CONV_TAP(0, win[0]); CONV_TAP(1, win[1]); CONV_TAP(2, win[2]); CONV_TAP(3, win[3]); CONV_TAP(4, nx);
#undef CONV_TAP
      v4u o; o.x = pk2(silu_fast(acc[0]), silu_fast(acc[1])); o.y = pk2(silu_fast(acc[2]), silu_fast(acc[3])); o.z = pk2(silu_fast(acc[4]), silu_fast(acc[5])); o.w = pk2(silu_fast(acc[6]), silu_fast(acc[7]));
      *(v4u*)(XC + (size_t)(row0 + i) * 1536 + c8) = o;
      win[0] = win[1]; win[1] = win[2]; win[2] = win[3]; win[3] = nx;
    } }
  }
  {
    const int lane = threadIdx.x & 63, wave = threadIdx.x >> 6, cl = lane & 7, seg = lane >> 3;
    for (int wt = blockIdx.x * NWAVES + wave; wt < NCH * 4; wt += gridDim.x * NWAVES) {
      const int gc = wt >> 2, col = (wt & 3) * 8 + cl, dir = col >> 4, h = col & 15;
      const float a = -fexp(a_log[col]), bias = dt_bias[col];
      float dtv[16], v[16]; float run = 0.f;
#pragma unroll
      for (int u = 0; u < 16; ++u) { const int s = seg * 16 + u, t = dir ? 127 - s : s; dtv[u] = softplusf(DTLR[((size_t)gc * 128 + t) * 64 + col] + bias); }
#pragma unroll
      for (int u = 0; u < 16; ++u) { run += dtv[u] * a; v[u] = run; }
      float off = 0.f;
#pragma unroll
      for (int sgi = 0; sgi < 7; ++sgi) { const float tot = __shfl(run, cl + 8 * sgi); off += (sgi < seg) ? tot : 0.f; }
#pragma unroll
      for (int u = 0; u < 16; ++u) { const int s = seg * 16 + u, t = dir ? 127 - s : s; const size_t row = (size_t)gc * 128 + t; SDT[row * 32 + col] = dtv[u]; SCS[row * 32 + col] = v[u] + off; }
      if (seg == 7) SDEC[(gc * 16 + h) * 2 + dir] = fexp(run + off);
    }
  }
}
DEV void ssd_u_phase(const bf16_t* XC, const float* SDT, const float* SCS, bf16_t* ST, LAS unsigned char* lds) {
  constexpr int XP = 272, BP = 144;
  LAS bf16_t* Xs = (LAS bf16_t*)lds; LAS bf16_t* Bs = (LAS bf16_t*)(lds + 128 * XP * 2); LAS float* wtab = (LAS float*)(lds + 128 * XP * 2 + 128 * BP * 2);
  const int tid = threadIdx.x, lane = tid & 63, wid = tid >> 6, r = lane & 15, Qd = lane >> 4, hl = wid >> 1, dir = wid & 1;
  for (int task = virt_block(); task < NCH * 4; task += gridDim.x) {
    const int gc = task >> 2, g = (task >> 1) & 1, hh = task & 1; const size_t r0 = (size_t)gc * 128; const int h0 = g * 8 + hh * 4;
    __syncthreads();
#pragma unroll
    for (int i = 0; i < 8; ++i) { const int cid = tid + 512 * i, row = cid >> 5, ch = cid & 31; *(LAS v4u*)(Xs + row * XP + ch * 8) = *(const v4u*)(XC + (r0 + row) * 1536 + h0 * 64 + ch * 8); }
#pragma unroll
    for (int i = 0; i < 4; ++i) { const int cid = tid + 512 * i, row = cid >> 4, ch = cid & 15; *(LAS v4u*)(Bs + row * BP + ch * 8) = *(const v4u*)(XC + (r0 + row) * 1536 + 1024 + g * 128 + ch * 8); }
    if (tid < 256) { const int d_ = tid >> 7, t = tid & 127;
      const f32x4 ce = *(const f32x4*)(SCS + (r0 + (d_ ? 0 : 127)) * 32 + d_ * 16 + h0), ct = *(const f32x4*)(SCS + (r0 + t) * 32 + d_ * 16 + h0), dt = *(const f32x4*)(SDT + (r0 + t) * 32 + d_ * 16 + h0);
      wtab[(0 * 2 + d_) * 128 + t] = fexp(ce.x - ct.x) * dt.x; wtab[(1 * 2 + d_) * 128 + t] = fexp(ce.y - ct.y) * dt.y; wtab[(2 * 2 + d_) * 128 + t] = fexp(ce.z - ct.z) * dt.z; wtab[(3 * 2 + d_) * 128 + t] = fexp(ce.w - ct.w) * dt.w; }
    __syncthreads();
    const LAS float* wt = wtab + wid * 128;
    bf16_t* Sp = ST + ((((size_t)gc * 16 + h0 + hl) * 2 + dir) * 64) * 128;
#pragma unroll 1
    for (int pp = 0; pp < 2; ++pp) {
      f32x4 acc[8][2];
#pragma unroll
      for (int nt = 0; nt < 8; ++nt) { acc[nt][0] = (f32x4){0.f, 0.f, 0.f, 0.f}; acc[nt][1] = (f32x4){0.f, 0.f, 0.f, 0.f}; }
#pragma unroll
      for (int k = 0; k < 4; ++k) {
        const f32x4 wlo = *(const LAS f32x4*)(wt + 32 * k + 4 * Qd), whi = *(const LAS f32x4*)(wt + 32 * k + 16 + 4 * Qd);
        bf16x8 xf[2];
#pragma unroll
        for (int pt = 0; pt < 2; ++pt) {
          const s16x4 lo = tr_read(Xs + (32 * k + 4 * Qd + (r >> 2)) * XP + hl * 64 + 32 * pp + 16 * pt + 4 * (r & 3));
          const s16x4 hi = tr_read(Xs + (32 * k + 16 + 4 * Qd + (r >> 2)) * XP + hl * 64 + 32 * pp + 16 * pt + 4 * (r & 3));
          const unsigned w0 = pk2(bf2f((bf16_t)lo[0]) * wlo[0], bf2f((bf16_t)lo[1]) * wlo[1]), w1 = pk2(bf2f((bf16_t)lo[2]) * wlo[2], bf2f((bf16_t)lo[3]) * wlo[3]);
          const unsigned w2 = pk2(bf2f((bf16_t)hi[0]) * whi[0], bf2f((bf16_t)hi[1]) * whi[1]), w3 = pk2(bf2f((bf16_t)hi[2]) * whi[2], bf2f((bf16_t)hi[3]) * whi[3]);
          xf[pt] = (bf16x8){(short)(w0 & 0xffff), (short)(w0 >> 16), (short)(w1 & 0xffff), (short)(w1 >> 16), (short)(w2 & 0xffff), (short)(w2 >> 16), (short)(w3 & 0xffff), (short)(w3 >> 16)};
        }
#pragma unroll
        for (int nt = 0; nt < 8; ++nt) {
          const s16x4 lo = tr_read(Bs + (32 * k + 4 * Qd + (r >> 2)) * BP + 16 * nt + 4 * (r & 3));
          const s16x4 hi = tr_read(Bs + (32 * k + 16 + 4 * Qd + (r >> 2)) * BP + 16 * nt + 4 * (r & 3));
          const bf16x8 bfr = (bf16x8){lo[0], lo[1], lo[2], lo[3], hi[0], hi[1], hi[2], hi[3]};
          acc[nt][0] = __builtin_amdgcn_mfma_f32_16x16x32_bf16(bfr, xf[0], acc[nt][0], 0, 0, 0);
          acc[nt][1] = __builtin_amdgcn_mfma_f32_16x16x32_bf16(bfr, xf[1], acc[nt][1], 0, 0, 0);
        }
      }
#pragma unroll
      for (int nt = 0; nt < 8; ++nt)
#pragma unroll
        for (int pt = 0; pt < 2; ++pt) { const f32x4 v = acc[nt][pt];
          *(unsigned long long*)(Sp + ((((2 * pp + pt) * 4 + (nt >> 1)) * 64 + ((nt & 1) * 2 + (Qd >> 1)) * 16 + r) * 8 + 4 * (Qd & 1))) = (unsigned long long)pk2(v[0], v[1]) | ((unsigned long long)pk2(v[2], v[3]) << 32); }
    }
  }
}
DEV void ssd_scan_phase(bf16_t* ST, const float* SDEC, bool wr) {
  for (int item = blockIdx.x * 512 + threadIdx.x; item < 2 * 16 * 2 * 2048; item += gridDim.x * 512) {
    const int e4 = item & 2047, dir = (item >> 11) & 1, h = (item >> 12) & 15, b = item >> 16;
    float S0 = 0.f, S1 = 0.f, S2 = 0.f, S3 = 0.f;
#define SCAN_GC(s) (!dir ? ((s) < 2 ? 128 + 2 * b + (s) : b * 64 + ((s) - 2)) : ((s) < 2 ? 128 + 2 * b + (1 - (s)) : b * 64 + (65 - (s))))
    for (int s0 = 0; s0 < 66; s0 += 6) {
      unsigned long long u[6]; float dec[6];
#pragma unroll
      for (int q = 0; q < 6; ++q) { const int gc = SCAN_GC(s0 + q); u[q] = *(const unsigned long long*)(ST + (((size_t)gc * 16 + h) * 2 + dir) * 8192 + e4 * 4); dec[q] = SDEC[(gc * 16 + h) * 2 + dir]; }
#pragma unroll
      for (int q = 0; q < 6; ++q) { const int gc = SCAN_GC(s0 + q);
        if (wr) *(unsigned long long*)(ST + (((size_t)gc * 16 + h) * 2 + dir) * 8192 + e4 * 4) = (unsigned long long)pk2(S0, S1) | ((unsigned long long)pk2(S2, S3) << 32);
        const unsigned lo = (unsigned)u[q], hi = (unsigned)(u[q] >> 32);
        S0 = dec[q] * S0 + __uint_as_float(lo << 16); S1 = dec[q] * S1 + __uint_as_float(lo & 0xffff0000u); S2 = dec[q] * S2 + __uint_as_float(hi << 16); S3 = dec[q] * S3 + __uint_as_float(hi & 0xffff0000u); }
    }
#undef SCAN_GC
  }
}
DEV bf16x8 scale_frag(bf16x8 f, float s) {
  bf16x8 o;
#pragma unroll
  for (int e = 0; e < 8; e += 2) { const unsigned w = pk2(bf2f((bf16_t)f[e]) * s, bf2f((bf16_t)f[e + 1]) * s); o[e] = (short)(w & 0xffff); o[e + 1] = (short)(w >> 16); }
  return o;
}
DEV void ssd_y_phase(const bf16_t* XC, const float* SDT, const float* SCS, const bf16_t* ST, const float* d_skip, bf16_t* Y0, float* SSQ, LAS unsigned char* lds, bool wr) {
  constexpr int XP = 272, BP = 136, SP = 72;
  LAS bf16_t* Xs = (LAS bf16_t*)lds; LAS bf16_t* Bs = (LAS bf16_t*)(lds + 128 * XP * 2);
  LAS float* tab = (LAS float*)(lds + 128 * XP * 2 + 128 * BP * 2);
  LAS float* ssq = tab + 4 * 4 * 128;
  LAS bf16_t* stg = (LAS bf16_t*)(ssq + 4 * 128);
  const int tid = threadIdx.x, lane = tid & 63, wid = tid >> 6, r = lane & 15, Qd = lane >> 4, hl = wid >> 1, ih = wid & 1;
  LAS bf16_t* mystg = stg + wid * 16 * SP;
  for (int task = virt_block(); task < NCH * 4; task += gridDim.x) {
    const int gc = task >> 2, g = (task >> 1) & 1, hh = task & 1; const size_t r0 = (size_t)gc * 128; const int h0 = g * 8 + hh * 4, h = h0 + hl;
    bf16x8 cstrip[4], cf[4][4];
#pragma unroll
    for (int ks = 0; ks < 4; ++ks) cstrip[ks] = *(const bf16x8*)(XC + (r0 + 16 * wid + r) * 1536 + 1280 + g * 128 + 32 * ks + 8 * Qd);
#pragma unroll
    for (int m = 0; m < 4; ++m)
#pragma unroll
      for (int ks = 0; ks < 4; ++ks) cf[m][ks] = *(const bf16x8*)(XC + (r0 + 64 * ih + 16 * m + r) * 1536 + 1280 + g * 128 + 32 * ks + 8 * Qd);
    __syncthreads();
#pragma unroll
    for (int i = 0; i < 8; ++i) { const int cid = tid + 512 * i, row = cid >> 5, ch = cid & 31; *(LAS v4u*)(Xs + row * XP + ch * 8) = *(const v4u*)(XC + (r0 + row) * 1536 + h0 * 64 + ch * 8); }
#pragma unroll
    for (int i = 0; i < 4; ++i) { const int cid = tid + 512 * i, row = cid >> 4, ch = cid & 15; *(LAS v4u*)(Bs + row * BP + ch * 8) = *(const v4u*)(XC + (r0 + row) * 1536 + 1024 + g * 128 + ch * 8); }
    { const int which = tid >> 7, t = tid & 127; const f32x4 v = *(const f32x4*)((which < 2 ? SCS : SDT) + (r0 + t) * 32 + (which & 1) * 16 + h0);
      tab[0 * 512 + which * 128 + t] = v.x; tab[1 * 512 + which * 128 + t] = v.y; tab[2 * 512 + which * 128 + t] = v.z; tab[3 * 512 + which * 128 + t] = v.w; }
    __syncthreads();
    {
      f32x4 cb[8];
#pragma unroll
      for (int t = 0; t < 8; ++t) { f32x4 c = {0.f, 0.f, 0.f, 0.f};
#pragma unroll
        for (int ks = 0; ks < 4; ++ks) { const bf16x8 bfr = *(const LAS bf16x8*)(Bs + (16 * t + r) * BP + 32 * ks + 8 * Qd); c = __builtin_amdgcn_mfma_f32_16x16x32_bf16(bfr, cstrip[ks], c, 0, 0, 0); }
        cb[t] = c; }
      __syncthreads();
#pragma unroll
      for (int t = 0; t < 8; ++t) *(LAS unsigned long long*)(Bs + (16 * wid + r) * BP + 16 * t + 4 * Qd) = (unsigned long long)pk2(cb[t][0], cb[t][1]) | ((unsigned long long)pk2(cb[t][2], cb[t][3]) << 32);
      __syncthreads();
    }
    const LAS float* csf = tab + hl * 512; const LAS float* csb = csf + 128; const LAS float* dtf = csf + 256; const LAS float* dtb = csf + 384;
    const float dsk = d_skip[h];
    f32x4 y[4][4];
#pragma unroll
    for (int m = 0; m < 4; ++m)
#pragma unroll
      for (int pt = 0; pt < 4; ++pt) y[m][pt] = (f32x4){0.f, 0.f, 0.f, 0.f};
    if (wr || !(PROBE_SKIP & 1))
#pragma unroll 1
    for (int dir = 0; dir < 2; ++dir) {
      const LAS float* csd = dir ? csb : csf; float sc[4];
#pragma unroll
      for (int m = 0; m < 4; ++m)
#pragma unroll
        for (int ks = 0; ks < 4; ++ks) asm volatile("" : "+v"(cf[m][ks]));
#pragma unroll
      for (int m = 0; m < 4; ++m) sc[m] = fexp(csd[64 * ih + 16 * m + r]);
      const bf16_t* Sp = ST + (((size_t)gc * 16 + h) * 2 + dir) * 8192 + lane * 8;
#pragma unroll
      for (int ks = 0; ks < 4; ++ks) {
        bf16x8 sf[4];
#pragma unroll
        for (int pt = 0; pt < 4; ++pt) sf[pt] = *(const bf16x8*)(Sp + (pt * 4 + ks) * 512);
#pragma unroll
        for (int m = 0; m < 4; ++m) { const bf16x8 a = scale_frag(cf[m][ks], sc[m]);
#pragma unroll
          for (int pt = 0; pt < 4; ++pt) y[m][pt] = __builtin_amdgcn_mfma_f32_16x16x32_bf16(a, sf[pt], y[m][pt], 0, 0, 0);
          __builtin_amdgcn_sched_barrier(0); }
      }
    }
#pragma unroll 1
    for (int m = 0; m < 4; ++m) {
      const int i0 = 64 * ih + 16 * m, i = i0 + r;
      const float cfi = csf[i], cbi = csb[i];
      v4u zpre[2];
#pragma unroll
      for (int q = 0; q < 2; ++q) { const int c = lane + 64 * q; zpre[q] = *(const v4u*)(Y0 + (r0 + i0 + (c >> 3)) * 2048 + h * 64 + (c & 7) * 8); }
      if (wr || !(PROBE_SKIP & 2))
#pragma unroll 1
      for (int k2 = 0; k2 < 4; ++k2) {
        const int j0 = 32 * k2 + 8 * Qd;
        const v4u cbv = *(const LAS v4u*)(Bs + i * BP + j0);
        const float cbe[8] = {__uint_as_float(cbv.x << 16), __uint_as_float(cbv.x & 0xffff0000u), __uint_as_float(cbv.y << 16), __uint_as_float(cbv.y & 0xffff0000u), __uint_as_float(cbv.z << 16), __uint_as_float(cbv.z & 0xffff0000u), __uint_as_float(cbv.w << 16), __uint_as_float(cbv.w & 0xffff0000u)};
        float pv[8];
        const bool dofwd = (32 * k2 <= i0 + 15), dobwd = (32 * k2 + 31 >= i0);
#pragma unroll
        for (int e = 0; e < 8; ++e) pv[e] = (j0 + e == i) ? dsk : 0.f;
        if (dofwd) { const f32x4 a0 = *(const LAS f32x4*)(csf + j0), a1 = *(const LAS f32x4*)(csf + j0 + 4), d0 = *(const LAS f32x4*)(dtf + j0), d1 = *(const LAS f32x4*)(dtf + j0 + 4);
          const float jc[8] = {a0.x, a0.y, a0.z, a0.w, a1.x, a1.y, a1.z, a1.w}; const float jd[8] = {d0.x, d0.y, d0.z, d0.w, d1.x, d1.y, d1.z, d1.w};
#pragma unroll
          for (int e = 0; e < 8; ++e) pv[e] += cbe[e] * fexp(j0 + e <= i ? cfi - jc[e] : -INFINITY) * jd[e]; }
        if (dobwd) { const f32x4 a0 = *(const LAS f32x4*)(csb + j0), a1 = *(const LAS f32x4*)(csb + j0 + 4), d0 = *(const LAS f32x4*)(dtb + j0), d1 = *(const LAS f32x4*)(dtb + j0 + 4);
          const float jc[8] = {a0.x, a0.y, a0.z, a0.w, a1.x, a1.y, a1.z, a1.w}; const float jd[8] = {d0.x, d0.y, d0.z, d0.w, d1.x, d1.y, d1.z, d1.w};
#pragma unroll
          for (int e = 0; e < 8; ++e) pv[e] += cbe[e] * fexp(j0 + e >= i ? cbi - jc[e] : -INFINITY) * jd[e]; }
        const unsigned w0 = pk2(pv[0], pv[1]), w1 = pk2(pv[2], pv[3]), w2 = pk2(pv[4], pv[5]), w3 = pk2(pv[6], pv[7]);
        const bf16x8 pa = (bf16x8){(short)(w0 & 0xffff), (short)(w0 >> 16), (short)(w1 & 0xffff), (short)(w1 >> 16), (short)(w2 & 0xffff), (short)(w2 >> 16), (short)(w3 & 0xffff), (short)(w3 >> 16)};
#pragma unroll
        for (int pt = 0; pt < 4; ++pt) {
          const s16x4 lo = tr_read(Xs + (32 * k2 + 8 * Qd + (r >> 2)) * XP + hl * 64 + 16 * pt + 4 * (r & 3));
          const s16x4 hi = tr_read(Xs + (32 * k2 + 8 * Qd + 4 + (r >> 2)) * XP + hl * 64 + 16 * pt + 4 * (r & 3));
          const bf16x8 xf = (bf16x8){lo[0], lo[1], lo[2], lo[3], hi[0], hi[1], hi[2], hi[3]};
          y[0][pt] = __builtin_amdgcn_mfma_f32_16x16x32_bf16(pa, xf, y[0][pt], 0, 0, 0);
        }
      }
      if (wr || !(PROBE_SKIP & 4)) {
#pragma unroll
      for (int pt = 0; pt < 4; ++pt)
#pragma unroll
        for (int jj = 0; jj < 4; ++jj) mystg[(4 * Qd + jj) * SP + 16 * pt + r] = f2bf(y[0][pt][jj]);
      LDS_WAIT(); asm volatile("" ::: "memory");
#pragma unroll
      for (int q = 0; q < 2; ++q) { const int c = lane + 64 * q, rowl = c >> 3, ch = c & 7; const int il = 64 * ih + 16 * m + rowl;
        const v4u yv = *(const LAS v4u*)(mystg + rowl * SP + ch * 8); bf16_t* zp = Y0 + (r0 + il) * 2048 + h * 64 + ch * 8; const v4u zv = zpre[q];
        const float v0 = __uint_as_float(yv.x << 16) * __uint_as_float(zv.x << 16), v1 = __uint_as_float(yv.x & 0xffff0000u) * __uint_as_float(zv.x & 0xffff0000u);
        const float v2 = __uint_as_float(yv.y << 16) * __uint_as_float(zv.y << 16), v3 = __uint_as_float(yv.y & 0xffff0000u) * __uint_as_float(zv.y & 0xffff0000u);
        const float v4 = __uint_as_float(yv.z << 16) * __uint_as_float(zv.z << 16), v5 = __uint_as_float(yv.z & 0xffff0000u) * __uint_as_float(zv.z & 0xffff0000u);
        const float v6 = __uint_as_float(yv.w << 16) * __uint_as_float(zv.w << 16), v7 = __uint_as_float(yv.w & 0xffff0000u) * __uint_as_float(zv.w & 0xffff0000u);
        float ss = (v0 * v0 + v1 * v1) + (v2 * v2 + v3 * v3) + (v4 * v4 + v5 * v5) + (v6 * v6 + v7 * v7);
        ss += __shfl_xor(ss, 1); ss += __shfl_xor(ss, 2); ss += __shfl_xor(ss, 4);
        v4u ov; ov.x = pk2(v0, v1); ov.y = pk2(v2, v3); ov.z = pk2(v4, v5); ov.w = pk2(v6, v7);
        if (wr) *(v4u*)zp = ov;
        if (ch == 0) ssq[hl * 128 + il] = ss; }
      LDS_WAIT(); asm volatile("" ::: "memory");
      }
#pragma unroll
      for (int pt = 0; pt < 4; ++pt) { y[0][pt] = y[1][pt]; y[1][pt] = y[2][pt]; y[2][pt] = y[3][pt]; }
    }
    __syncthreads();
    if (tid < 128) SSQ[((r0 + tid) * 2 + g) * 2 + hh] = (ssq[tid] + ssq[128 + tid]) + (ssq[256 + tid] + ssq[384 + tid]);
  }
}

typedef _Float16 h16_t;
typedef _Float16 h16x8 __attribute__((ext_vector_type(8)));
DEV const h16_t* gcs_row(const h16_t* wsb, const h16_t* outb, size_t row) {
  return row < 9472 ? (const h16_t*)((const char*)wsb + 237 * MiB + 512 * 1024) + row * 1024 : (row < 13824 ? (const h16_t*)((const char*)outb + 55 * MiB + 512 * 1024) + (row - 9472) * 1024 : (const h16_t*)((const char*)wsb + 2 * MiB) + (row - 13824) * 1024); }
DEV h16_t* gcs_row_w(h16_t* wsb, h16_t* outb, size_t row) { return (h16_t*)gcs_row(wsb, outb, row); }
DEV float logsig_fast(float x) { return fminf(x, 0.f) - 0.6931471805599453f * __builtin_amdgcn_logf(1.f + __builtin_amdgcn_exp2f(-1.4426950408889634f * fabsf(x))); }
DEV void gla_cs_phase(const float* DTLR, const float* gw, const float* gb, h16_t* GCSL, h16_t* GCSC, float* GDEC, LAS unsigned char* lds, unsigned* queue) {
  const int lane = threadIdx.x & 63, wave = threadIdx.x >> 6;
  LAS float* lrs = (LAS float*)(lds + wave * 8192);
  LAS h16_t* tile = (LAS h16_t*)(lds + 65536 + wave * 1024);
  for (;;) {
    unsigned wt_ = 0u; if (lane == 0) wt_ = __hip_atomic_fetch_add(queue, 1u, __ATOMIC_RELAXED, __HIP_MEMORY_SCOPE_AGENT);
    wt_ = (unsigned)__builtin_amdgcn_readfirstlane((int)wt_); if (wt_ >= (unsigned)(NCH * 2 * 8)) break;
    const int wt = (int)wt_;
    const int gc = wt >> 4, dir = (wt >> 3) & 1, k = (wt & 7) * 64 + lane;
#pragma unroll
    for (int q = 0; q < 8; ++q) { const int c = lane + 64 * q, row = c >> 2, part = c & 3;
      *(LAS f32x4*)(lrs + row * 16 + part * 4) = *(const f32x4*)(DTLR + ((size_t)gc * 128 + row) * 64 + 32 + dir * 16 + part * 4); }
    float wv[16];
#pragma unroll
    for (int q = 0; q < 16; ++q) wv[q] = gw[(dir * 16 + q) * 512 + k];
    const float bias = gb[dir * 512 + k];
    LDS_WAIT(); asm volatile("" ::: "memory");
    float run = 0.f;
#pragma unroll 1
    for (int s0 = 0; s0 < 128; s0 += 8) {
      float lg[8];
#pragma unroll
      for (int u = 0; u < 8; ++u) { const int s = s0 + u, t = dir ? 127 - s : s; const LAS float* lr = lrs + t * 16;
        const f32x4 l0 = *(const LAS f32x4*)lr, l1 = *(const LAS f32x4*)(lr + 4), l2 = *(const LAS f32x4*)(lr + 8), l3 = *(const LAS f32x4*)(lr + 12);
        const float x = bias + l0.x * wv[0] + l0.y * wv[1] + l0.z * wv[2] + l0.w * wv[3] + l1.x * wv[4] + l1.y * wv[5] + l1.z * wv[6] + l1.w * wv[7]
                        + l2.x * wv[8] + l2.y * wv[9] + l2.z * wv[10] + l2.w * wv[11] + l3.x * wv[12] + l3.y * wv[13] + l3.z * wv[14] + l3.w * wv[15];
        lg[u] = logsig_fast(x) * (1.f / 16.f); }
#pragma unroll
      for (int u = 0; u < 8; ++u) { run += lg[u]; tile[u * 64 + lane] = (h16_t)run; }
      LDS_WAIT(); asm volatile("" ::: "memory");
      { const int u = lane >> 3, ch = lane & 7, s = s0 + u, t = dir ? 127 - s : s;
        *(v4u*)(gcs_row_w(GCSL, GCSC, (size_t)gc * 128 + t) + dir * 512 + (k - lane) + ch * 8) = *(const LAS v4u*)(tile + u * 64 + ch * 8); }
      LDS_WAIT(); asm volatile("" ::: "memory");
    }
    GDEC[((gc * 4 + (k >> 7)) * 2 + dir) * 128 + (k & 127)] = fexp(run);
    LDS_WAIT(); asm volatile("" ::: "memory");
  }
}
DEV void gla_u_phase(const bf16_t* K0, const bf16_t* V0, const h16_t* GCSL, const h16_t* GCSC, bf16_t* ST, LAS unsigned char* lds) {
  constexpr int VP = 272, KP = 144;
  LAS bf16_t* Vs = (LAS bf16_t*)lds; LAS bf16_t* Kd = (LAS bf16_t*)(lds + 128 * VP * 2);
  const int tid = threadIdx.x, lane = tid & 63, wid = tid >> 6, r = lane & 15, Qd = lane >> 4;
  for (int task = virt_block(); task < NCH * 4; task += gridDim.x) {
    const int gc = task >> 2, h = task & 3; const size_t r0 = (size_t)gc * 128;
    __syncthreads();
#pragma unroll
    for (int i = 0; i < 8; ++i) { const int cid = tid + 512 * i, row = cid >> 5, ch = cid & 31; *(LAS v4u*)(Vs + row * VP + ch * 8) = *(const v4u*)(V0 + (r0 + row) * 1024 + h * 256 + ch * 8); }
#pragma unroll
    for (int i = 0; i < 4; ++i) { const int cid = tid + 512 * i, t = cid >> 4, ch = cid & 15;
      const v4u kv = *(const v4u*)(K0 + (r0 + t) * 512 + h * 128 + ch * 8);
      const float kf[8] = {__uint_as_float(kv.x << 16), __uint_as_float(kv.x & 0xffff0000u), __uint_as_float(kv.y << 16), __uint_as_float(kv.y & 0xffff0000u), __uint_as_float(kv.z << 16), __uint_as_float(kv.z & 0xffff0000u), __uint_as_float(kv.w << 16), __uint_as_float(kv.w & 0xffff0000u)};
#pragma unroll
      for (int dir = 0; dir < 2; ++dir) {
        const h16x8 ce = *(const h16x8*)(gcs_row(GCSL, GCSC, r0 + (dir ? 0 : 127)) + dir * 512 + h * 128 + ch * 8), ct = *(const h16x8*)(gcs_row(GCSL, GCSC, r0 + t) + dir * 512 + h * 128 + ch * 8);
        v4u o; o.x = pk2(kf[0] * fexp((float)ce[0] - (float)ct[0]), kf[1] * fexp((float)ce[1] - (float)ct[1])); o.y = pk2(kf[2] * fexp((float)ce[2] - (float)ct[2]), kf[3] * fexp((float)ce[3] - (float)ct[3]));
        o.z = pk2(kf[4] * fexp((float)ce[4] - (float)ct[4]), kf[5] * fexp((float)ce[5] - (float)ct[5])); o.w = pk2(kf[6] * fexp((float)ce[6] - (float)ct[6]), kf[7] * fexp((float)ce[7] - (float)ct[7]));
        *(LAS v4u*)(Kd + dir * 128 * KP + t * KP + ch * 8) = o; } }
    __syncthreads();
#pragma unroll 1
    for (int dir = 0; dir < 2; ++dir) {
      const LAS bf16_t* Kb = Kd + dir * 128 * KP;
      f32x4 acc[8][2];
#pragma unroll
      for (int dt = 0; dt < 8; ++dt) { acc[dt][0] = (f32x4){0.f, 0.f, 0.f, 0.f}; acc[dt][1] = (f32x4){0.f, 0.f, 0.f, 0.f}; }
      {
        bf16x8 vfA[2], vfB[2], kA[2], kB[2], kC[2];
#define LDVF(dst, k_) do { _Pragma("unroll") for (int et = 0; et < 2; ++et) { const s16x4 lo = tr_read(Vs + (32 * (k_) + 4 * Qd + (r >> 2)) * VP + 32 * wid + 16 * et + 4 * (r & 3)); const s16x4 hi = tr_read(Vs + (32 * (k_) + 16 + 4 * Qd + (r >> 2)) * VP + 32 * wid + 16 * et + 4 * (r & 3)); \
          dst[et] = (bf16x8){lo[0], lo[1], lo[2], lo[3], hi[0], hi[1], hi[2], hi[3]}; } } while (0)
#define LDKF(dst, g_) do { _Pragma("unroll") for (int q_ = 0; q_ < 2; ++q_) { const int k_ = (g_) >> 2, dt_ = ((g_) & 3) * 2 + q_; const s16x4 lo = tr_read(Kb + (32 * k_ + 4 * Qd + (r >> 2)) * KP + 16 * dt_ + 4 * (r & 3)); const s16x4 hi = tr_read(Kb + (32 * k_ + 16 + 4 * Qd + (r >> 2)) * KP + 16 * dt_ + 4 * (r & 3)); \
          dst[q_] = (bf16x8){lo[0], lo[1], lo[2], lo[3], hi[0], hi[1], hi[2], hi[3]}; } } while (0)
#define MMKF(src_, g_) do { _Pragma("unroll") for (int q_ = 0; q_ < 2; ++q_) { const int dt_ = ((g_) & 3) * 2 + q_; \
          if ((((g_) >> 2) & 1) == 0) { acc[dt_][0] = __builtin_amdgcn_mfma_f32_16x16x32_bf16(src_[q_], vfA[0], acc[dt_][0], 0, 0, 0); acc[dt_][1] = __builtin_amdgcn_mfma_f32_16x16x32_bf16(src_[q_], vfA[1], acc[dt_][1], 0, 0, 0); } \
          else { acc[dt_][0] = __builtin_amdgcn_mfma_f32_16x16x32_bf16(src_[q_], vfB[0], acc[dt_][0], 0, 0, 0); acc[dt_][1] = __builtin_amdgcn_mfma_f32_16x16x32_bf16(src_[q_], vfB[1], acc[dt_][1], 0, 0, 0); } } } while (0)
        LDVF(vfA, 0); LDVF(vfB, 1);
        LDKF(kA, 0);
        LDKF(kB, 1);
        LDKF(kC, 2);
        __builtin_amdgcn_sched_barrier(0);
        MMKF(kA, 0); __builtin_amdgcn_sched_barrier(0);
        LDKF(kA, 3); __builtin_amdgcn_sched_barrier(0);
        MMKF(kB, 1); __builtin_amdgcn_sched_barrier(0);
        LDKF(kB, 4); __builtin_amdgcn_sched_barrier(0);
        MMKF(kC, 2); __builtin_amdgcn_sched_barrier(0);
        LDKF(kC, 5); __builtin_amdgcn_sched_barrier(0);
        MMKF(kA, 3); __builtin_amdgcn_sched_barrier(0); LDVF(vfA, 2); __builtin_amdgcn_sched_barrier(0);
        LDKF(kA, 6); __builtin_amdgcn_sched_barrier(0);
        MMKF(kB, 4); __builtin_amdgcn_sched_barrier(0);
        LDKF(kB, 7); __builtin_amdgcn_sched_barrier(0);
        MMKF(kC, 5); __builtin_amdgcn_sched_barrier(0);
        LDKF(kC, 8); __builtin_amdgcn_sched_barrier(0);
        MMKF(kA, 6); __builtin_amdgcn_sched_barrier(0);
        LDKF(kA, 9); __builtin_amdgcn_sched_barrier(0);
        MMKF(kB, 7); __builtin_amdgcn_sched_barrier(0); LDVF(vfB, 3); __builtin_amdgcn_sched_barrier(0);
        LDKF(kB, 10); __builtin_amdgcn_sched_barrier(0);
        MMKF(kC, 8); __builtin_amdgcn_sched_barrier(0);
        LDKF(kC, 11); __builtin_amdgcn_sched_barrier(0);
        MMKF(kA, 9); __builtin_amdgcn_sched_barrier(0);
        LDKF(kA, 12); __builtin_amdgcn_sched_barrier(0);
        MMKF(kB, 10); __builtin_amdgcn_sched_barrier(0);
        LDKF(kB, 13); __builtin_amdgcn_sched_barrier(0);
        MMKF(kC, 11); __builtin_amdgcn_sched_barrier(0);
        LDKF(kC, 14); __builtin_amdgcn_sched_barrier(0);
        MMKF(kA, 12); __builtin_amdgcn_sched_barrier(0);
        LDKF(kA, 15); __builtin_amdgcn_sched_barrier(0);
        MMKF(kB, 13); __builtin_amdgcn_sched_barrier(0);
        MMKF(kC, 14); __builtin_amdgcn_sched_barrier(0);
        MMKF(kA, 15); __builtin_amdgcn_sched_barrier(0);
#undef LDVF
#undef LDKF
#undef MMKF
      }
      bf16_t* Sp = ST + (((size_t)gc * 4 + h) * 2 + dir) * 32768;
#pragma unroll
      for (int dt = 0; dt < 8; ++dt)
#pragma unroll
        for (int et = 0; et < 2; ++et) { const f32x4 v = acc[dt][et];
          *(unsigned long long*)(Sp + ((((2 * wid + et) * 4 + (dt >> 1)) * 64 + ((dt & 1) * 2 + (Qd >> 1)) * 16 + r) * 8 + 4 * (Qd & 1))) = (unsigned long long)pk2(v[0], v[1]) | ((unsigned long long)pk2(v[2], v[3]) << 32); }
    }
  }
}
DEV void gla_scan_phase(bf16_t* ST, const float* GDEC, bool wr) {
  for (int item = blockIdx.x * 512 + threadIdx.x; item < 2 * 4 * 2 * 8192; item += gridDim.x * 512) {
    const int e4 = item & 8191, dir = (item >> 13) & 1, h = (item >> 14) & 3, b = item >> 16; const int d0 = 32 * ((e4 >> 7) & 3) + 8 * ((e4 >> 5) & 3) + 4 * (e4 & 1);
    float S0 = 0.f, S1 = 0.f, S2 = 0.f, S3 = 0.f;
#define SCAN_GC(s) (!dir ? ((s) < 2 ? 128 + 2 * b + (s) : b * 64 + ((s) - 2)) : ((s) < 2 ? 128 + 2 * b + (1 - (s)) : b * 64 + (65 - (s))))
    for (int s0 = 0; s0 < 66; s0 += 6) {
      unsigned long long u[6]; f32x4 dec[6];
#pragma unroll
      for (int q = 0; q < 6; ++q) { const int gc = SCAN_GC(s0 + q); u[q] = *(const unsigned long long*)(ST + (((size_t)gc * 4 + h) * 2 + dir) * 32768 + e4 * 4); dec[q] = *(const f32x4*)(GDEC + ((gc * 4 + h) * 2 + dir) * 128 + d0); }
#pragma unroll
      for (int q = 0; q < 6; ++q) { const int gc = SCAN_GC(s0 + q);
        if (wr) *(unsigned long long*)(ST + (((size_t)gc * 4 + h) * 2 + dir) * 32768 + e4 * 4) = (unsigned long long)pk2(S0, S1) | ((unsigned long long)pk2(S2, S3) << 32);
        const unsigned lo = (unsigned)u[q], hi = (unsigned)(u[q] >> 32);
        S0 = dec[q].x * S0 + __uint_as_float(lo << 16); S1 = dec[q].y * S1 + __uint_as_float(lo & 0xffff0000u); S2 = dec[q].z * S2 + __uint_as_float(hi << 16); S3 = dec[q].w * S3 + __uint_as_float(hi & 0xffff0000u); }
    }
#undef SCAN_GC
  }
}
DEV void gla_o_phase(const bf16_t* Q0, const bf16_t* K0, const bf16_t* V0, const h16_t* GCSL, const h16_t* GCSC, const bf16_t* ST, const float* gla_norm, bf16_t* Y0, LAS unsigned char* lds, bool wr) {
  constexpr int VP = 272, KP = 136;
  LAS bf16_t* Vs = (LAS bf16_t*)lds; LAS bf16_t* Kd = (LAS bf16_t*)(lds + 128 * VP * 2);
  const int tid = threadIdx.x, lane = tid & 63, wid = tid >> 6, r = lane & 15, Qd = lane >> 4;
  const float scale = 0.08838834764831845f;
  for (int task = virt_block(); task < NCH * 4; task += gridDim.x) {
    const int gc = task >> 2, h = task & 3; const size_t r0 = (size_t)gc * 128;
    __syncthreads();
#pragma unroll
    for (int i = 0; i < 8; ++i) { const int cid = tid + 512 * i, row = cid >> 5, ch = cid & 31; *(LAS v4u*)(Vs + row * VP + ch * 8) = *(const v4u*)(V0 + (r0 + row) * 1024 + h * 256 + ch * 8); }
#pragma unroll
    for (int i = 0; i < 4; ++i) { const int cid = tid + 512 * i, t = cid >> 4, ch = cid & 15;
      const v4u kv = *(const v4u*)(K0 + (r0 + t) * 512 + h * 128 + ch * 8);
      const float kf[8] = {__uint_as_float(kv.x << 16), __uint_as_float(kv.x & 0xffff0000u), __uint_as_float(kv.y << 16), __uint_as_float(kv.y & 0xffff0000u), __uint_as_float(kv.z << 16), __uint_as_float(kv.z & 0xffff0000u), __uint_as_float(kv.w << 16), __uint_as_float(kv.w & 0xffff0000u)};
#pragma unroll
      for (int dir = 0; dir < 2; ++dir) {
        const h16x8 ct = *(const h16x8*)(gcs_row(GCSL, GCSC, r0 + t) + dir * 512 + h * 128 + ch * 8);
        v4u o; o.x = pk2(kf[0] * fexp(-(float)ct[0]), kf[1] * fexp(-(float)ct[1])); o.y = pk2(kf[2] * fexp(-(float)ct[2]), kf[3] * fexp(-(float)ct[3]));
        o.z = pk2(kf[4] * fexp(-(float)ct[4]), kf[5] * fexp(-(float)ct[5])); o.w = pk2(kf[6] * fexp(-(float)ct[6]), kf[7] * fexp(-(float)ct[7]));
        *(LAS v4u*)(Kd + dir * 128 * KP + t * KP + ch * 8) = o; } }
    __syncthreads();
    const int i = 16 * wid + r;
    f32x4 o[16];
#pragma unroll
    for (int et = 0; et < 16; ++et) o[et] = (f32x4){0.f, 0.f, 0.f, 0.f};
#pragma unroll 1
    for (int dir = 0; dir < 2; ++dir) {
      bf16x8 qd[4];
      { const h16_t* ci = gcs_row(GCSL, GCSC, r0 + i) + dir * 512 + h * 128; const bf16_t* qp = Q0 + (r0 + i) * 512 + h * 128;
#pragma unroll
        for (int ks = 0; ks < 4; ++ks) { const v4u qv = *(const v4u*)(qp + 32 * ks + 8 * Qd); const h16x8 cc = *(const h16x8*)(ci + 32 * ks + 8 * Qd);
          const f32x4 c0 = {(float)cc[0], (float)cc[1], (float)cc[2], (float)cc[3]}, c1 = {(float)cc[4], (float)cc[5], (float)cc[6], (float)cc[7]};
          const unsigned w0 = pk2(__uint_as_float(qv.x << 16) * scale * fexp(c0.x), __uint_as_float(qv.x & 0xffff0000u) * scale * fexp(c0.y));
          const unsigned w1 = pk2(__uint_as_float(qv.y << 16) * scale * fexp(c0.z), __uint_as_float(qv.y & 0xffff0000u) * scale * fexp(c0.w));
          const unsigned w2 = pk2(__uint_as_float(qv.z << 16) * scale * fexp(c1.x), __uint_as_float(qv.z & 0xffff0000u) * scale * fexp(c1.y));
          const unsigned w3 = pk2(__uint_as_float(qv.w << 16) * scale * fexp(c1.z), __uint_as_float(qv.w & 0xffff0000u) * scale * fexp(c1.w));
          qd[ks] = (bf16x8){(short)(w0 & 0xffff), (short)(w0 >> 16), (short)(w1 & 0xffff), (short)(w1 >> 16), (short)(w2 & 0xffff), (short)(w2 >> 16), (short)(w3 & 0xffff), (short)(w3 >> 16)}; } }
      const bf16_t* Sp = ST + (((size_t)gc * 4 + h) * 2 + dir) * 32768 + lane * 8;
      {
        bf16x8 sA[4], sB[4];
#pragma unroll
        for (int q = 0; q < 4; ++q) sA[q] = *(const bf16x8*)(Sp + (q * 4 + 0) * 512);
#pragma unroll
        for (int bi = 0; bi < 16; ++bi) {
          const int ks = bi >> 2, e0 = 4 * (bi & 3);
          if (bi + 1 < 16) { const int ks2 = (bi + 1) >> 2, e2 = 4 * ((bi + 1) & 3);
#pragma unroll
            for (int q = 0; q < 4; ++q) { if (bi & 1) sA[q] = *(const bf16x8*)(Sp + ((e2 + q) * 4 + ks2) * 512); else sB[q] = *(const bf16x8*)(Sp + ((e2 + q) * 4 + ks2) * 512); } }
#pragma unroll
          for (int q = 0; q < 4; ++q) o[e0 + q] = __builtin_amdgcn_mfma_f32_16x16x32_bf16(qd[ks], (bi & 1) ? sB[q] : sA[q], o[e0 + q], 0, 0, 0);
          __builtin_amdgcn_sched_barrier(0);
        }
      }
      const LAS bf16_t* Kb = Kd + dir * 128 * KP;
#pragma unroll 1
      for (int k2 = 0; k2 < 4; ++k2) {
        const bool need = dir ? (2 * k2 + 1 >= wid) : (2 * k2 <= wid);
        if (!need) continue;
        bf16x8 pa;
#pragma unroll
        for (int tt = 0; tt < 2; ++tt) { const int t = 2 * k2 + tt;
          f32x4 c = {0.f, 0.f, 0.f, 0.f};
#pragma unroll
          for (int ks = 0; ks < 4; ++ks) { const bf16x8 kfr = *(const LAS bf16x8*)(Kb + (16 * t + r) * KP + 32 * ks + 8 * Qd); c = __builtin_amdgcn_mfma_f32_16x16x32_bf16(kfr, qd[ks], c, 0, 0, 0); }
          float pv[4];
#pragma unroll
          for (int jj = 0; jj < 4; ++jj) { const int j = 16 * t + 4 * Qd + jj; const bool ok = dir ? (j >= i) : (j <= i); pv[jj] = ok ? c[jj] : 0.f; }
          const unsigned w0 = pk2(pv[0], pv[1]), w1 = pk2(pv[2], pv[3]);
          pa[tt * 4 + 0] = (short)(w0 & 0xffff); pa[tt * 4 + 1] = (short)(w0 >> 16); pa[tt * 4 + 2] = (short)(w1 & 0xffff); pa[tt * 4 + 3] = (short)(w1 >> 16); }
#pragma unroll
        for (int et = 0; et < 16; ++et) {
          const s16x4 lo = tr_read(Vs + (32 * k2 + 4 * Qd + (r >> 2)) * VP + 16 * et + 4 * (r & 3));
          const s16x4 hi = tr_read(Vs + (32 * k2 + 16 + 4 * Qd + (r >> 2)) * VP + 16 * et + 4 * (r & 3));
          const bf16x8 vf = (bf16x8){lo[0], lo[1], lo[2], lo[3], hi[0], hi[1], hi[2], hi[3]};
          o[et] = __builtin_amdgcn_mfma_f32_16x16x32_bf16(pa, vf, o[et], 0, 0, 0); }
      }
    }
    asm volatile("s_nop 15\n\ts_nop 15\n\ts_nop 15\n\ts_nop 15" ::: "memory");
    __syncthreads();
    { constexpr int GP = 264;
      LAS bf16_t* stg = (LAS bf16_t*)lds + wid * (16 * GP);
      float gn_[16];
#pragma unroll
      for (int et = 0; et < 16; ++et) gn_[et] = gla_norm[h * 256 + 16 * et + r];
#pragma unroll
      for (int jj = 0; jj < 4; ++jj) { float ss = 0.f;
#pragma unroll
        for (int et = 0; et < 16; ++et) ss += o[et][jj] * o[et][jj];
        ss += __shfl_xor(ss, 1); ss += __shfl_xor(ss, 2); ss += __shfl_xor(ss, 4); ss += __shfl_xor(ss, 8);
        const float rstd = rsqrtf(ss * (1.f / 256.f) + EPS);
        LAS bf16_t* srow = stg + (4 * Qd + jj) * GP;
#pragma unroll
        for (int e = 0; e < 8; ++e) { const float a0 = o[2 * e][jj] * rstd * gn_[2 * e], a1 = o[2 * e + 1][jj] * rstd * gn_[2 * e + 1];
          const float p0 = __shfl_xor(a0, 1), p1 = __shfl_xor(a1, 1);
          const unsigned w = (r & 1) ? pk2(p1, a1) : pk2(a0, p0); const int col = (r & 1) ? 16 * (2 * e + 1) + r - 1 : 16 * (2 * e) + r;
          *(LAS unsigned*)(srow + col) = w; } }
      LDS_WAIT(); asm volatile("" ::: "memory");
#pragma unroll
      for (int q = 0; q < 8; ++q) { const int c = lane + 64 * q, rowl = c >> 5, ch = c & 31;
        bf16_t* gp = Y0 + (r0 + 16 * wid + rowl) * 2048 + 1024 + h * 256 + ch * 8;
        const v4u ov = *(const LAS v4u*)(stg + rowl * GP + ch * 8), gv = *(const v4u*)gp;
        v4u w; w.x = pk2(__uint_as_float(ov.x << 16) * __uint_as_float(gv.x << 16), __uint_as_float(ov.x & 0xffff0000u) * __uint_as_float(gv.x & 0xffff0000u));
        w.y = pk2(__uint_as_float(ov.y << 16) * __uint_as_float(gv.y << 16), __uint_as_float(ov.y & 0xffff0000u) * __uint_as_float(gv.y & 0xffff0000u));
        w.z = pk2(__uint_as_float(ov.z << 16) * __uint_as_float(gv.z << 16), __uint_as_float(ov.z & 0xffff0000u) * __uint_as_float(gv.z & 0xffff0000u));
        w.w = pk2(__uint_as_float(ov.w << 16) * __uint_as_float(gv.w << 16), __uint_as_float(ov.w & 0xffff0000u) * __uint_as_float(gv.w & 0xffff0000u));
        if (wr) *(v4u*)gp = w; }
      LDS_WAIT(); asm volatile("" ::: "memory"); }
  }
}

typedef __attribute__((address_space(1))) unsigned gu32;
#define RLX_AGENT __ATOMIC_RELAXED, __HIP_MEMORY_SCOPE_AGENT
#define XB_TMO      128
#define XB_XCNT(j)  (256  + 64 * (j))
#define XB_XSUB(j)  (1280 + 64 * (j))
#define XB_XGEN(j)  (2304 + 64 * (j))
#define XB_TOP      3328
#define XB_TOPGEN   3392
#define XCD_BAR_WORDS 3456
#define XB_SPIN_CAP (1u << 18)

__device__ __forceinline__ unsigned xb_ld(unsigned* p)              { return __hip_atomic_load(p, __ATOMIC_RELAXED, __HIP_MEMORY_SCOPE_AGENT); }
__device__ __forceinline__ unsigned xb_add(unsigned* p, unsigned v) { return __hip_atomic_fetch_add(p, v, __ATOMIC_RELAXED, __HIP_MEMORY_SCOPE_AGENT); }
__device__ __forceinline__ unsigned xb_xcc_id() { return (unsigned)__builtin_amdgcn_s_getreg((3 << 11) | 20) & 0xFu; }
#define XB_SPIN(cond, bar) do { unsigned _sp = 0; while (cond) { __builtin_amdgcn_s_sleep(1); \
    if ((++_sp & 255u) == 0u) { if (xb_ld(&(bar)[XB_TMO])) break; if (_sp > XB_SPIN_CAP) { atomicAdd(&(bar)[XB_TMO], 1u); break; } } } } while (0)

struct XcdBarrier {
    unsigned* bar; unsigned x;
    volatile LAS unsigned* st;
};

__device__ __forceinline__ XcdBarrier xcd_barrier_post(unsigned* bar, volatile LAS unsigned* st) {
    XcdBarrier b; b.bar = bar; b.x = xb_xcc_id(); b.st = st;
    if (threadIdx.x == 0) (void)xb_add(&bar[XB_XCNT(b.x)], 1u);
    return b;
}
__device__ __forceinline__ void xcd_barrier_complete(unsigned* bar, unsigned x, unsigned& nloc, unsigned& nx) {
    const unsigned G = gridDim.x * gridDim.y * gridDim.z;
    unsigned sum, cnt, mine, sp = 0u;
    for (;;) {
        sum = 0u; cnt = 0u; mine = 0u;
#pragma unroll
        for (unsigned j = 0; j < 16; ++j) { const unsigned c = xb_ld(&bar[XB_XCNT(j)]); sum += c; cnt += (c > 0u) ? 1u : 0u; mine = (j == x) ? c : mine; }
        if (sum == G) break;
        __builtin_amdgcn_s_sleep(1);
        if ((++sp & 255u) == 0u) { if (xb_ld(&bar[XB_TMO])) break; if (sp > XB_SPIN_CAP) { atomicAdd(&bar[XB_TMO], 1u); break; } }
    }
    nloc = mine > 0u ? mine : 1u; nx = cnt > 0u ? cnt : 1u;
}

__device__ __forceinline__ void xcd_barrier(const XcdBarrier& b) {
    asm volatile("s_waitcnt vmcnt(0)" ::: "memory");
    __syncthreads();
    if (threadIdx.x == 0) {
        unsigned* bar = b.bar;
        __builtin_amdgcn_s_waitcnt(0);
        unsigned nloc = b.st[0], nx = b.st[1];
        if (nloc == 0u) { xcd_barrier_complete(bar, b.x, nloc, nx); b.st[0] = nloc; b.st[1] = nx; }
        const unsigned old = xb_add(&bar[XB_XSUB(b.x)], 1u);
        const unsigned gen = old / nloc;
        if (old + 1u == (gen + 1u) * nloc) {
            __builtin_amdgcn_fence(__ATOMIC_RELEASE, "agent");
            asm volatile("s_waitcnt vmcnt(0)" ::: "memory");
            const unsigned og = xb_add(&bar[XB_TOP], 1u);
            const unsigned tg = og / nx;
            if (og + 1u == (tg + 1u) * nx) xb_add(&bar[XB_TOPGEN], 1u);
            else XB_SPIN(xb_ld(&bar[XB_TOPGEN]) == tg, bar);
            __builtin_amdgcn_fence(__ATOMIC_ACQUIRE, "agent");
            xb_add(&bar[XB_XGEN(b.x)], 1u);
            asm volatile("s_waitcnt vmcnt(0)" ::: "memory");
        } else {
            XB_SPIN(xb_ld(&bar[XB_XGEN(b.x)]) == gen, bar);
            __builtin_amdgcn_fence(__ATOMIC_ACQUIRE, "agent");
            asm volatile("s_waitcnt vmcnt(0)" ::: "memory");
        }
    }
    __syncthreads();
}

__global__ void __launch_bounds__(NWAVES * 64, 2) __attribute__((amdgpu_num_sgpr(92))) mega(Params p) {
  extern __shared__ __attribute__((aligned(16))) unsigned char lds_raw[];
  LAS unsigned char* lds = (LAS unsigned char*)lds_raw;
  volatile LAS unsigned* MISC = (volatile LAS unsigned*)(lds + MISC_OFF);
  if (threadIdx.x < 16) MISC[threadIdx.x] = 0u;
  __syncthreads();
  XcdBarrier bar = xcd_barrier_post((unsigned*)(p.ws + WS_CTL), MISC + 8);
  unsigned char* ws = p.ws;
  float* MOD = (float*)(ws + WS_MOD);
  bf16_t* H0 = (bf16_t*)p.out; float* X1 = p.out;
  const int lo = p.ph_lo, hi = p.ph_hi;
#define IN(k) (lo <= (k) && (k) < hi)
#define SEAM(k) do { if ((k) + 1 < hi) xcd_barrier(bar); } while (0)
#define PH(k, ...) if (IN(k)) { if ((PROBE_MASK >> (k)) & 1u) { const bool wr = (p.rep < 0); (void)wr; __VA_ARGS__; xcd_barrier(bar); } { const bool wr = true; (void)wr; __VA_ARGS__; } SEAM(k); }
  PH(0, prologue_phase(p, lds))
  PH(1, prep_phase(p.in[0], p.in[2], p.in[4], MOD, H0))
  PH(2, {
    pg8::Gemm g{H0, (const bf16_t*)(ws + WS_W1T), MA, E_INP, D}; pg8::StaticOrder S; S.init(MA, E_INP, gridDim.x, (int)blockIdx.x);
    pg8::EpiProj0 E{(bf16_t*)(ws + WS_Y0), (bf16_t*)(ws + WS_XBC), (bf16_t*)(ws + WS_Q0), (bf16_t*)(ws + WS_K0), (bf16_t*)(ws + WS_V0), (float*)(ws + WS_DTLR)};
    pg8::gemm_phase<pg8::EpiProj0, pg8::StaticOrder, true, true>(lds, g, S, E); })
  PH(3, ssd_prep_phase((const bf16_t*)(ws + WS_XBC), p.in[8], p.in[9], (bf16_t*)p.out, (const float*)(ws + WS_DTLR), p.in[10], p.in[11], (float*)((char*)p.out + DO_SDT), (float*)((char*)p.out + DO_SCS), (float*)(ws + WS_SDEC)))
  PH(4, { ssd_u_phase((const bf16_t*)p.out, (const float*)((char*)p.out + DO_SDT), (const float*)((char*)p.out + DO_SCS), (bf16_t*)(ws + WS_STATE), lds);
    { const int nbusy = (NCH * 4) % (int)gridDim.x, nfree = (int)gridDim.x - nbusy;
      const int vb_ = virt_block(); if (vb_ >= nbusy || nfree <= 0) { __syncthreads(); late_weights(p, lds, nfree > 0 ? vb_ - nbusy : vb_, nfree > 0 ? nfree : (int)gridDim.x); } } })
  PH(5, ssd_scan_phase((bf16_t*)(ws + WS_STATE), (const float*)(ws + WS_SDEC), wr))
  PH(6, { ssd_y_phase((const bf16_t*)p.out, (const float*)((char*)p.out + DO_SDT), (const float*)((char*)p.out + DO_SCS), (const bf16_t*)(ws + WS_STATE), p.in[12], (bf16_t*)(ws + WS_Y0), (float*)(ws + WS_SSQ), lds, wr);
    if (wr) gla_cs_phase((const float*)(ws + WS_DTLR), p.in[14], p.in[15], (h16_t*)ws, (h16_t*)p.out, (float*)(ws + WS_GDEC), lds, (unsigned*)(ws + WS_CTL) + CW_CSQ); })
  PH(8, gla_u_phase((const bf16_t*)(ws + WS_K0), (const bf16_t*)(ws + WS_V0), (const h16_t*)ws, (const h16_t*)p.out, (bf16_t*)(ws + WS_STATE), lds))
  PH(9, gla_scan_phase((bf16_t*)(ws + WS_STATE), (const float*)(ws + WS_GDEC), wr))
  PH(10, gla_o_phase((const bf16_t*)(ws + WS_Q0), (const bf16_t*)(ws + WS_K0), (const bf16_t*)(ws + WS_V0), (const h16_t*)ws, (const h16_t*)p.out, (const bf16_t*)(ws + WS_STATE), p.in[16], (bf16_t*)(ws + WS_Y0), lds, wr))
  PH(11, {
    pg8::Gemm g{(const bf16_t*)(ws + WS_Y0), (const bf16_t*)(ws + WS_W2T), ML, D, 2048}; pg8::StaticOrder S; S.init(ML, D, gridDim.x, (int)blockIdx.x);
    const float* SSQ = (const float*)(ws + WS_SSQ);
    LAS float* rs = (LAS float*)(lds + 131072);
    { pg8::Unit u0; if (S.next(0, u0) && threadIdx.x < 256) { const size_t row = (size_t)u0.pm * 256 + threadIdx.x;
        const float r0 = rsqrtf((SSQ[(row * 2 + 0) * 2] + SSQ[(row * 2 + 0) * 2 + 1]) * (1.f / 512.f) + EPS), r1 = rsqrtf((SSQ[(row * 2 + 1) * 2] + SSQ[(row * 2 + 1) * 2 + 1]) * (1.f / 512.f) + EPS);
        rs[threadIdx.x * 2] = r0 / r1; rs[threadIdx.x * 2 + 1] = r1; } }
    __syncthreads();
    float* SSQ1 = (float*)(ws + WS_SSQ1); bf16_t* H1 = (bf16_t*)(ws + WS_H1); const float* g1 = p.in[18]; const float* MOD1 = MOD + 3 * 3072;
    pg8::EpiResidH E{p.in[0], X1, MOD, g1, MOD1, H1, SSQ1};
    pg8::gemm_phase<pg8::EpiResidH, pg8::StaticOrder, true, true, true>(lds, g, S, E, rs);
    const float* ctx = p.in[2]; const float* gate = MOD + 2 * 3072 + 2048; const float* sc1c = MOD1 + 2 * 3072 + 1024;
    small_gemm_splitk((const bf16_t*)(ws + WS_Y0) + (size_t)ML * 2048, 2048, (const bf16_t*)(ws + WS_W2T), 2048, 2048, MC, D, lds, SSQ1 + ML, SSQ + (size_t)ML * 4,
               [=](int m, int n, float v, float vn) { const float x1 = ctx[(size_t)m * D + n] + gate[n] * v, x1n = ctx[(size_t)m * D + (n ^ 1)] + gate[n ^ 1] * vn;
                 if (!(n & 1)) *(unsigned*)(H1 + (size_t)(ML + m) * D + n) = pk2(x1 * g1[n] * (1.f + sc1c[n]), x1n * g1[n + 1] * (1.f + sc1c[n + 1])); return x1 * x1; }); })
  PH(13, {
    pg8::Gemm g{(const bf16_t*)(ws + WS_H1), (const bf16_t*)(ws + WS_W3T), ML, O_IN, D}; pg8::StaticOrder S; S.init(ML, O_IN, gridDim.x, (int)blockIdx.x);
    pg8::EpiProj1 E{(bf16_t*)(ws + WS_K1), (bf16_t*)(ws + WS_V1), (bf16_t*)(ws + WS_Q1), (bf16_t*)(ws + WS_G1), p.in[22], p.in[23], (const float*)(ws + WS_ROPE), (LAS float*)(lds + 131072), (const float*)(ws + WS_SSQ1), (const float*)(ws + WS_CB)};
    pg8::gemm_phase<pg8::EpiProj1, pg8::StaticOrder, true, true>(lds, g, S, E);
    bf16_t* K1 = (bf16_t*)(ws + WS_K1); bf16_t* V1 = (bf16_t*)(ws + WS_V1);
    small_gemm_splitk((const bf16_t*)(ws + WS_H1) + (size_t)ML * D, D, (const bf16_t*)(ws + WS_W3T), D, D, MC, 1024, lds, nullptr, nullptr,
               [=](int m, int n, float v, float vn) { if (n & 1) return 0.f; const float* CB = (const float*)(ws + WS_CB) + 2 * O_IN; const float rs1 = rsqrtf(((const float*)(ws + WS_SSQ1))[ML + m] * (1.f / 1024.f) + EPS);
                 const unsigned w = pk2(v * rs1 + CB[n], vn * rs1 + CB[n + 1]);
                 if (n < 512) *(unsigned*)(K1 + (size_t)(ML + m) * 512 + n) = w; else *(unsigned*)(V1 + (size_t)(ML + m) * 512 + (n - 512)) = w; return 0.f; }); })
  PH(15, attn_phase((bf16_t*)(ws + WS_Q1), (const bf16_t*)(ws + WS_K1), (const bf16_t*)(ws + WS_V1), (const bf16_t*)(ws + WS_G1), p.in[24], p.in[22], p.in[23], lds, wr))
  PH(16, {
    pg8::Gemm g{(const bf16_t*)(ws + WS_Q1), (const bf16_t*)(ws + WS_W4T), ML, D, 2048}; pg8::StaticOrder S; S.init(ML, D, gridDim.x, (int)blockIdx.x);
    pg8::EpiResid E{X1, p.out, MOD + 3 * 3072, wr};
    pg8::gemm_phase<pg8::EpiResid, pg8::StaticOrder, true, true>(lds, g, S, E); })
#undef PH
#undef IN
#undef SEAM
}
extern "C" void kernel_launch(void* const* d_in, const int* in_sizes, int n_in, void* d_out, int out_size, void* d_ws, size_t ws_size, hipStream_t stream) {
  static int grid_blocks = 0;
  if (!grid_blocks) {
    int dev = 0, cus = 0, per_cu = 0;
    hipGetDevice(&dev);
    hipDeviceGetAttribute(&cus, hipDeviceAttributeMultiprocessorCount, dev);
    hipFuncSetAttribute((const void*)mega, hipFuncAttributeMaxDynamicSharedMemorySize, LDS_BYTES);
    hipOccupancyMaxActiveBlocksPerMultiprocessor(&per_cu, (const void*)mega, NWAVES * 64, LDS_BYTES);
    if (per_cu < 1) { fprintf(stderr, "kernel_launch: occupancy query says %d blocks per CU\n", per_cu); per_cu = 1; }
    if (per_cu > 1) per_cu = 1;
    grid_blocks = cus * per_cu;
  }
  hipMemsetAsync((char*)d_ws + WS_CTL, 0, 256 * 1024, stream);
  Params base{};
  for (int i = 0; i < 26; ++i) base.in[i] = (const float*)d_in[i];
  base.out = (float*)d_out; base.ws = (unsigned char*)d_ws;
  auto launch = [&](int lo, int hi) {
    Params p = base; p.ph_lo = lo; p.ph_hi = hi; p.rep = (int)PROBE_MASK; void* args[] = {&p};
    hipError_t e = hipLaunchCooperativeKernel((const void*)mega, dim3(grid_blocks), dim3(NWAVES * 64), args, LDS_BYTES, stream);
    if (e != hipSuccess) fprintf(stderr, "cooperative launch failed: %s (grid %d)\n", hipGetErrorString(e), grid_blocks);
  };
  launch(0, 17);
}
```

Before: 1.096 ms.

## Raise wave priority around MFMA loops and compute softmax row sums via MFMA

```diff
diff --git a/kernel.hip b/kernel.hip
--- a/kernel.hip
+++ b/kernel.hip
@@ -639,7 +639,8 @@
     for (int m = 0; m < 2; ++m)
 #pragma unroll
       for (int n = 0; n < 8; ++n) o[m][n] = (f32x4){0.f, 0.f, 0.f, 0.f};
-    float lsum[2] = {0.f, 0.f};
+    f32x4 osum[2] = {{0.f, 0.f, 0.f, 0.f}, {0.f, 0.f, 0.f, 0.f}};
+    const bf16x8 ones8 = {(short)0x3f80, (short)0x3f80, (short)0x3f80, (short)0x3f80, (short)0x3f80, (short)0x3f80, (short)0x3f80, (short)0x3f80};
     for (int i = 0; i < ntile; ++i) {
       const int buf = i & 1;
       if (i + 1 < ntile) LOAD_TILE(i + 1);
@@ -653,6 +654,7 @@
 #define LDK(dst, g_) do { _Pragma("unroll") for (int q_ = 0; q_ < 2; ++q_) dst[q_] = *(const LAS bf16x8*)(Kb + (16 * (((g_) & 1) * 2 + q_) + r) * KP + ((g_) >> 1) * 32 + 8 * Qd); } while (0)
 #define MMK(src_, g_) do { _Pragma("unroll") for (int q_ = 0; q_ < 2; ++q_) { const int t_ = ((g_) & 1) * 2 + q_, ks_ = (g_) >> 1; s[t_][0] = __builtin_amdgcn_mfma_f32_16x16x32_bf16(src_[q_], qf[0][ks_], s[t_][0], 0, 0, 0); s[t_][1] = __builtin_amdgcn_mfma_f32_16x16x32_bf16(src_[q_], qf[1][ks_], s[t_][1], 0, 0, 0); } } while (0)
         LDK(kA, 0); LDK(kB, 1); __builtin_amdgcn_sched_barrier(0);
+        __builtin_amdgcn_s_setprio(1);
         MMK(kA, 0); __builtin_amdgcn_sched_barrier(0); LDK(kA, 2); __builtin_amdgcn_sched_barrier(0);
         MMK(kB, 1); __builtin_amdgcn_sched_barrier(0); LDK(kB, 3); __builtin_amdgcn_sched_barrier(0);
         MMK(kA, 2); __builtin_amdgcn_sched_barrier(0); LDK(kA, 4); __builtin_amdgcn_sched_barrier(0);
@@ -661,6 +663,7 @@
         MMK(kB, 5); __builtin_amdgcn_sched_barrier(0); LDK(kB, 7); __builtin_amdgcn_sched_barrier(0);
         MMK(kA, 6); __builtin_amdgcn_sched_barrier(0);
         MMK(kB, 7); __builtin_amdgcn_sched_barrier(0);
+        __builtin_amdgcn_s_setprio(0);
 #undef LDK
 #undef MMK
       }
@@ -669,7 +672,7 @@
         _Pragma("unroll") for (int t = 0; t < 4; ++t) { float pv[4]; \
           _Pragma("unroll") for (int j = 0; j < 4; ++j) { const int kj = 16 * t + 4 * Qd + j; float pj = __builtin_amdgcn_exp2f(s[t][m][j]); \
             if (MT == 1) pj = (kj >= qi) ? pj : 0.f; else if (MT == 2) pj = (kj <= qi) ? pj : 0.f; \
-            pv[j] = pj; lsum[m] += pj; } \
+            pv[j] = pj; } \
           const unsigned w0 = pk2(pv[0], pv[1]), w1 = pk2(pv[2], pv[3]); \
           pa[m][t >> 1][(t & 1) * 4 + 0] = (short)(w0 & 0xffff); pa[m][t >> 1][(t & 1) * 4 + 1] = (short)(w0 >> 16); \
           pa[m][t >> 1][(t & 1) * 4 + 2] = (short)(w1 & 0xffff); pa[m][t >> 1][(t & 1) * 4 + 3] = (short)(w1 >> 16); } } } while (0)
@@ -683,12 +686,15 @@
 #define MMV(src_, g_) do { _Pragma("unroll") for (int q_ = 0; q_ < 4; ++q_) { const int k2_ = (g_) >> 1, n_ = ((g_) & 1) * 4 + q_; \
           o[0][n_] = __builtin_amdgcn_mfma_f32_16x16x32_bf16(pa[0][k2_], src_[q_], o[0][n_], 0, 0, 0); o[1][n_] = __builtin_amdgcn_mfma_f32_16x16x32_bf16(pa[1][k2_], src_[q_], o[1][n_], 0, 0, 0); } } while (0)
         LDV(vA, 0); LDV(vB, 1); __builtin_amdgcn_sched_barrier(0);
+        __builtin_amdgcn_s_setprio(1);
         MMV(vA, 0); __builtin_amdgcn_sched_barrier(0); LDV(vA, 2); __builtin_amdgcn_sched_barrier(0);
         MMV(vB, 1); __builtin_amdgcn_sched_barrier(0); LDV(vB, 3); __builtin_amdgcn_sched_barrier(0);
         MMV(vA, 2); __builtin_amdgcn_sched_barrier(0);
         MMV(vB, 3); __builtin_amdgcn_sched_barrier(0);
 #undef LDV
 #undef MMV
+        _Pragma("unroll") for (int m = 0; m < 2; ++m) _Pragma("unroll") for (int k2 = 0; k2 < 2; ++k2) osum[m] = __builtin_amdgcn_mfma_f32_16x16x32_bf16(pa[m][k2], ones8, osum[m], 0, 0, 0);
+        __builtin_amdgcn_s_setprio(0);
       }
       if (i + 1 < ntile) STORE_TILE(buf ^ 1, i + 1);
       __syncthreads();
@@ -697,14 +703,11 @@
     const int ntask = task + (int)gridDim.x; const bool more = ntask < 1024;
     if (more) { SET_TASK(ntask); LOAD_Q(); LOAD_TILE(0); }
     const float sk = __builtin_amdgcn_exp2f(sink[hq_c] * 1.4426950408889634f - mb);
-#pragma unroll
-    for (int m = 0; m < 2; ++m) { float l = lsum[m]; l += __shfl_xor(l, 16); l += __shfl_xor(l, 32); if (Qd == 0) dsc[wid * 32 + 16 * m + r] = 1.f / (l + sk); }
-    LDS_WAIT(); asm volatile("" ::: "memory");
     { LAS bf16_t* stg = (LAS bf16_t*)lds + wid * 32 * 136;
 #pragma unroll
       for (int m = 0; m < 2; ++m)
 #pragma unroll
-        for (int j = 0; j < 4; ++j) { const float inv = dsc[wid * 32 + 16 * m + 4 * Qd + j];
+        for (int j = 0; j < 4; ++j) { const float inv = __builtin_amdgcn_rcpf(osum[m][j] + sk);
 #pragma unroll
           for (int n = 0; n < 8; ++n) stg[(16 * m + 4 * Qd + j) * 136 + 16 * n + r] = f2bf(o[m][n][j] * inv); }
       LDS_WAIT(); asm volatile("" ::: "memory");
@@ -816,6 +819,7 @@
           const unsigned w2 = pk2(bf2f((bf16_t)hi[0]) * whi[0], bf2f((bf16_t)hi[1]) * whi[1]), w3 = pk2(bf2f((bf16_t)hi[2]) * whi[2], bf2f((bf16_t)hi[3]) * whi[3]);
           xf[pt] = (bf16x8){(short)(w0 & 0xffff), (short)(w0 >> 16), (short)(w1 & 0xffff), (short)(w1 >> 16), (short)(w2 & 0xffff), (short)(w2 >> 16), (short)(w3 & 0xffff), (short)(w3 >> 16)};
         }
+        __builtin_amdgcn_s_setprio(1);
 #pragma unroll
         for (int nt = 0; nt < 8; ++nt) {
           const s16x4 lo = tr_read(Bs + (32 * k + 4 * Qd + (r >> 2)) * BP + 16 * nt + 4 * (r & 3));
@@ -824,6 +828,7 @@
           acc[nt][0] = __builtin_amdgcn_mfma_f32_16x16x32_bf16(bfr, xf[0], acc[nt][0], 0, 0, 0);
           acc[nt][1] = __builtin_amdgcn_mfma_f32_16x16x32_bf16(bfr, xf[1], acc[nt][1], 0, 0, 0);
         }
+        __builtin_amdgcn_s_setprio(0);
       }
 #pragma unroll
       for (int nt = 0; nt < 8; ++nt)
@@ -880,7 +885,8 @@
 #pragma unroll
     for (int i = 0; i < 4; ++i) { const int cid = tid + 512 * i, row = cid >> 4, ch = cid & 15; *(LAS v4u*)(Bs + row * BP + ch * 8) = *(const v4u*)(XC + (r0 + row) * 1536 + 1024 + g * 128 + ch * 8); }
     { const int which = tid >> 7, t = tid & 127; const f32x4 v = *(const f32x4*)((which < 2 ? SCS : SDT) + (r0 + t) * 32 + (which & 1) * 16 + h0);
-      tab[0 * 512 + which * 128 + t] = v.x; tab[1 * 512 + which * 128 + t] = v.y; tab[2 * 512 + which * 128 + t] = v.z; tab[3 * 512 + which * 128 + t] = v.w; }
+      const float l2_ = which < 2 ? 1.4426950408889634f : 1.f;
+      tab[0 * 512 + which * 128 + t] = v.x * l2_; tab[1 * 512 + which * 128 + t] = v.y * l2_; tab[2 * 512 + which * 128 + t] = v.z * l2_; tab[3 * 512 + which * 128 + t] = v.w * l2_; }
     __syncthreads();
     {
       f32x4 cb[8];
@@ -904,25 +910,22 @@
     if (wr || !(PROBE_SKIP & 1))
 #pragma unroll 1
     for (int dir = 0; dir < 2; ++dir) {
-      const LAS float* csd = dir ? csb : csf; float sc[4];
-#pragma unroll
-      for (int m = 0; m < 4; ++m)
-#pragma unroll
-        for (int ks = 0; ks < 4; ++ks) asm volatile("" : "+v"(cf[m][ks]));
-#pragma unroll
-      for (int m = 0; m < 4; ++m) sc[m] = fexp(csd[64 * ih + 16 * m + r]);
+      const LAS float* csd = dir ? csb : csf; f32x4 sc4[4];
+#pragma unroll
+      for (int m = 0; m < 4; ++m) { const f32x4 c4 = *(const LAS f32x4*)(csd + 64 * ih + 16 * m + 4 * Qd);
+        sc4[m] = (f32x4){__builtin_amdgcn_exp2f(c4[0]), __builtin_amdgcn_exp2f(c4[1]), __builtin_amdgcn_exp2f(c4[2]), __builtin_amdgcn_exp2f(c4[3])}; }
       const bf16_t* Sp = ST + (((size_t)gc * 16 + h) * 2 + dir) * 8192 + lane * 8;
-#pragma unroll
-      for (int ks = 0; ks < 4; ++ks) {
-        bf16x8 sf[4];
-#pragma unroll
-        for (int pt = 0; pt < 4; ++pt) sf[pt] = *(const bf16x8*)(Sp + (pt * 4 + ks) * 512);
-#pragma unroll
-        for (int m = 0; m < 4; ++m) { const bf16x8 a = scale_frag(cf[m][ks], sc[m]);
-#pragma unroll
-          for (int pt = 0; pt < 4; ++pt) y[m][pt] = __builtin_amdgcn_mfma_f32_16x16x32_bf16(a, sf[pt], y[m][pt], 0, 0, 0);
-          __builtin_amdgcn_sched_barrier(0); }
-      }
+      bf16x8 sfA[4];
+#define LDSF(dst, pt_) do { _Pragma("unroll") for (int ks = 0; ks < 4; ++ks) dst[ks] = *(const bf16x8*)(Sp + ((pt_) * 4 + ks) * 512); } while (0)
+#define MMSF(src_, pt_) do { __builtin_amdgcn_s_setprio(1); _Pragma("unroll") for (int m = 0; m < 4; ++m) { f32x4 t_ = {0.f, 0.f, 0.f, 0.f}; \
+        _Pragma("unroll") for (int ks = 0; ks < 4; ++ks) t_ = __builtin_amdgcn_mfma_f32_16x16x32_bf16(cf[m][ks], src_[ks], t_, 0, 0, 0); \
+        y[m][pt_] += sc4[m] * t_; } __builtin_amdgcn_s_setprio(0); } while (0)
+      LDSF(sfA, 0); MMSF(sfA, 0);
+      LDSF(sfA, 1); MMSF(sfA, 1);
+      LDSF(sfA, 2); MMSF(sfA, 2);
+      LDSF(sfA, 3); MMSF(sfA, 3);
+#undef LDSF
+#undef MMSF
     }
 #pragma unroll 1
     for (int m = 0; m < 4; ++m) {
@@ -943,12 +946,20 @@
         for (int e = 0; e < 8; ++e) pv[e] = (j0 + e == i) ? dsk : 0.f;
         if (dofwd) { const f32x4 a0 = *(const LAS f32x4*)(csf + j0), a1 = *(const LAS f32x4*)(csf + j0 + 4), d0 = *(const LAS f32x4*)(dtf + j0), d1 = *(const LAS f32x4*)(dtf + j0 + 4);
           const float jc[8] = {a0.x, a0.y, a0.z, a0.w, a1.x, a1.y, a1.z, a1.w}; const float jd[8] = {d0.x, d0.y, d0.z, d0.w, d1.x, d1.y, d1.z, d1.w};
-#pragma unroll
-          for (int e = 0; e < 8; ++e) pv[e] += cbe[e] * fexp(j0 + e <= i ? cfi - jc[e] : -INFINITY) * jd[e]; }
+          if (32 * k2 + 31 <= i0) {
+#pragma unroll
+            for (int e = 0; e < 8; ++e) pv[e] += cbe[e] * __builtin_amdgcn_exp2f(cfi - jc[e]) * jd[e]; }
+          else {
+#pragma unroll
+            for (int e = 0; e < 8; ++e) pv[e] += cbe[e] * __builtin_amdgcn_exp2f(j0 + e <= i ? cfi - jc[e] : -INFINITY) * jd[e]; } }
         if (dobwd) { const f32x4 a0 = *(const LAS f32x4*)(csb + j0), a1 = *(const LAS f32x4*)(csb + j0 + 4), d0 = *(const LAS f32x4*)(dtb + j0), d1 = *(const LAS f32x4*)(dtb + j0 + 4);
           const float jc[8] = {a0.x, a0.y, a0.z, a0.w, a1.x, a1.y, a1.z, a1.w}; const float jd[8] = {d0.x, d0.y, d0.z, d0.w, d1.x, d1.y, d1.z, d1.w};
-#pragma unroll
-          for (int e = 0; e < 8; ++e) pv[e] += cbe[e] * fexp(j0 + e >= i ? cbi - jc[e] : -INFINITY) * jd[e]; }
+          if (32 * k2 >= i0 + 15) {
+#pragma unroll
+            for (int e = 0; e < 8; ++e) pv[e] += cbe[e] * __builtin_amdgcn_exp2f(cbi - jc[e]) * jd[e]; }
+          else {
+#pragma unroll
+            for (int e = 0; e < 8; ++e) pv[e] += cbe[e] * __builtin_amdgcn_exp2f(j0 + e >= i ? cbi - jc[e] : -INFINITY) * jd[e]; } }
         const unsigned w0 = pk2(pv[0], pv[1]), w1 = pk2(pv[2], pv[3]), w2 = pk2(pv[4], pv[5]), w3 = pk2(pv[6], pv[7]);
         const bf16x8 pa = (bf16x8){(short)(w0 & 0xffff), (short)(w0 >> 16), (short)(w1 & 0xffff), (short)(w1 >> 16), (short)(w2 & 0xffff), (short)(w2 >> 16), (short)(w3 & 0xffff), (short)(w3 >> 16)};
 #pragma unroll
@@ -1057,52 +1068,23 @@
       f32x4 acc[8][2];
 #pragma unroll
       for (int dt = 0; dt < 8; ++dt) { acc[dt][0] = (f32x4){0.f, 0.f, 0.f, 0.f}; acc[dt][1] = (f32x4){0.f, 0.f, 0.f, 0.f}; }
-      {
-        bf16x8 vfA[2], vfB[2], kA[2], kB[2], kC[2];
-#define LDVF(dst, k_) do { _Pragma("unroll") for (int et = 0; et < 2; ++et) { const s16x4 lo = tr_read(Vs + (32 * (k_) + 4 * Qd + (r >> 2)) * VP + 32 * wid + 16 * et + 4 * (r & 3)); const s16x4 hi = tr_read(Vs + (32 * (k_) + 16 + 4 * Qd + (r >> 2)) * VP + 32 * wid + 16 * et + 4 * (r & 3)); \
-          dst[et] = (bf16x8){lo[0], lo[1], lo[2], lo[3], hi[0], hi[1], hi[2], hi[3]}; } } while (0)
-#define LDKF(dst, g_) do { _Pragma("unroll") for (int q_ = 0; q_ < 2; ++q_) { const int k_ = (g_) >> 2, dt_ = ((g_) & 3) * 2 + q_; const s16x4 lo = tr_read(Kb + (32 * k_ + 4 * Qd + (r >> 2)) * KP + 16 * dt_ + 4 * (r & 3)); const s16x4 hi = tr_read(Kb + (32 * k_ + 16 + 4 * Qd + (r >> 2)) * KP + 16 * dt_ + 4 * (r & 3)); \
-          dst[q_] = (bf16x8){lo[0], lo[1], lo[2], lo[3], hi[0], hi[1], hi[2], hi[3]}; } } while (0)
-#define MMKF(src_, g_) do { _Pragma("unroll") for (int q_ = 0; q_ < 2; ++q_) { const int dt_ = ((g_) & 3) * 2 + q_; \
-          if ((((g_) >> 2) & 1) == 0) { acc[dt_][0] = __builtin_amdgcn_mfma_f32_16x16x32_bf16(src_[q_], vfA[0], acc[dt_][0], 0, 0, 0); acc[dt_][1] = __builtin_amdgcn_mfma_f32_16x16x32_bf16(src_[q_], vfA[1], acc[dt_][1], 0, 0, 0); } \
-          else { acc[dt_][0] = __builtin_amdgcn_mfma_f32_16x16x32_bf16(src_[q_], vfB[0], acc[dt_][0], 0, 0, 0); acc[dt_][1] = __builtin_amdgcn_mfma_f32_16x16x32_bf16(src_[q_], vfB[1], acc[dt_][1], 0, 0, 0); } } } while (0)
-        LDVF(vfA, 0); LDVF(vfB, 1);
-        LDKF(kA, 0);
-        LDKF(kB, 1);
-        LDKF(kC, 2);
-        __builtin_amdgcn_sched_barrier(0);
-        MMKF(kA, 0); __builtin_amdgcn_sched_barrier(0);
-        LDKF(kA, 3); __builtin_amdgcn_sched_barrier(0);
-        MMKF(kB, 1); __builtin_amdgcn_sched_barrier(0);
-        LDKF(kB, 4); __builtin_amdgcn_sched_barrier(0);
-        MMKF(kC, 2); __builtin_amdgcn_sched_barrier(0);
-        LDKF(kC, 5); __builtin_amdgcn_sched_barrier(0);
-        MMKF(kA, 3); __builtin_amdgcn_sched_barrier(0); LDVF(vfA, 2); __builtin_amdgcn_sched_barrier(0);
-        LDKF(kA, 6); __builtin_amdgcn_sched_barrier(0);
-        MMKF(kB, 4); __builtin_amdgcn_sched_barrier(0);
-        LDKF(kB, 7); __builtin_amdgcn_sched_barrier(0);
-        MMKF(kC, 5); __builtin_amdgcn_sched_barrier(0);
-        LDKF(kC, 8); __builtin_amdgcn_sched_barrier(0);
-        MMKF(kA, 6); __builtin_amdgcn_sched_barrier(0);
-        LDKF(kA, 9); __builtin_amdgcn_sched_barrier(0);
-        MMKF(kB, 7); __builtin_amdgcn_sched_barrier(0); LDVF(vfB, 3); __builtin_amdgcn_sched_barrier(0);
-        LDKF(kB, 10); __builtin_amdgcn_sched_barrier(0);
-        MMKF(kC, 8); __builtin_amdgcn_sched_barrier(0);
-        LDKF(kC, 11); __builtin_amdgcn_sched_barrier(0);
-        MMKF(kA, 9); __builtin_amdgcn_sched_barrier(0);
-        LDKF(kA, 12); __builtin_amdgcn_sched_barrier(0);
-        MMKF(kB, 10); __builtin_amdgcn_sched_barrier(0);
-        LDKF(kB, 13); __builtin_amdgcn_sched_barrier(0);
-        MMKF(kC, 11); __builtin_amdgcn_sched_barrier(0);
-        LDKF(kC, 14); __builtin_amdgcn_sched_barrier(0);
-        MMKF(kA, 12); __builtin_amdgcn_sched_barrier(0);
-        LDKF(kA, 15); __builtin_amdgcn_sched_barrier(0);
-        MMKF(kB, 13); __builtin_amdgcn_sched_barrier(0);
-        MMKF(kC, 14); __builtin_amdgcn_sched_barrier(0);
-        MMKF(kA, 15); __builtin_amdgcn_sched_barrier(0);
-#undef LDVF
-#undef LDKF
-#undef MMKF
+#pragma unroll
+      for (int k = 0; k < 4; ++k) {
+        bf16x8 vf[2];
+#pragma unroll
+        for (int et = 0; et < 2; ++et) {
+          const s16x4 lo = tr_read(Vs + (32 * k + 4 * Qd + (r >> 2)) * VP + 32 * wid + 16 * et + 4 * (r & 3));
+          const s16x4 hi = tr_read(Vs + (32 * k + 16 + 4 * Qd + (r >> 2)) * VP + 32 * wid + 16 * et + 4 * (r & 3));
+          vf[et] = (bf16x8){lo[0], lo[1], lo[2], lo[3], hi[0], hi[1], hi[2], hi[3]}; }
+        __builtin_amdgcn_s_setprio(1);
+#pragma unroll
+        for (int dt = 0; dt < 8; ++dt) {
+          const s16x4 lo = tr_read(Kb + (32 * k + 4 * Qd + (r >> 2)) * KP + 16 * dt + 4 * (r & 3));
+          const s16x4 hi = tr_read(Kb + (32 * k + 16 + 4 * Qd + (r >> 2)) * KP + 16 * dt + 4 * (r & 3));
+          const bf16x8 kfr = (bf16x8){lo[0], lo[1], lo[2], lo[3], hi[0], hi[1], hi[2], hi[3]};
+          acc[dt][0] = __builtin_amdgcn_mfma_f32_16x16x32_bf16(kfr, vf[0], acc[dt][0], 0, 0, 0);
+          acc[dt][1] = __builtin_amdgcn_mfma_f32_16x16x32_bf16(kfr, vf[1], acc[dt][1], 0, 0, 0); }
+        __builtin_amdgcn_s_setprio(0);
       }
       bf16_t* Sp = ST + (((size_t)gc * 4 + h) * 2 + dir) * 32768;
 #pragma unroll
@@ -1179,8 +1161,10 @@
           if (bi + 1 < 16) { const int ks2 = (bi + 1) >> 2, e2 = 4 * ((bi + 1) & 3);
 #pragma unroll
             for (int q = 0; q < 4; ++q) { if (bi & 1) sA[q] = *(const bf16x8*)(Sp + ((e2 + q) * 4 + ks2) * 512); else sB[q] = *(const bf16x8*)(Sp + ((e2 + q) * 4 + ks2) * 512); } }
+          __builtin_amdgcn_s_setprio(1);
 #pragma unroll
           for (int q = 0; q < 4; ++q) o[e0 + q] = __builtin_amdgcn_mfma_f32_16x16x32_bf16(qd[ks], (bi & 1) ? sB[q] : sA[q], o[e0 + q], 0, 0, 0);
+          __builtin_amdgcn_s_setprio(0);
           __builtin_amdgcn_sched_barrier(0);
         }
       }
@@ -1200,12 +1184,14 @@
           for (int jj = 0; jj < 4; ++jj) { const int j = 16 * t + 4 * Qd + jj; const bool ok = dir ? (j >= i) : (j <= i); pv[jj] = ok ? c[jj] : 0.f; }
           const unsigned w0 = pk2(pv[0], pv[1]), w1 = pk2(pv[2], pv[3]);
           pa[tt * 4 + 0] = (short)(w0 & 0xffff); pa[tt * 4 + 1] = (short)(w0 >> 16); pa[tt * 4 + 2] = (short)(w1 & 0xffff); pa[tt * 4 + 3] = (short)(w1 >> 16); }
+        __builtin_amdgcn_s_setprio(1);
 #pragma unroll
         for (int et = 0; et < 16; ++et) {
           const s16x4 lo = tr_read(Vs + (32 * k2 + 4 * Qd + (r >> 2)) * VP + 16 * et + 4 * (r & 3));
           const s16x4 hi = tr_read(Vs + (32 * k2 + 16 + 4 * Qd + (r >> 2)) * VP + 16 * et + 4 * (r & 3));
           const bf16x8 vf = (bf16x8){lo[0], lo[1], lo[2], lo[3], hi[0], hi[1], hi[2], hi[3]};
           o[et] = __builtin_amdgcn_mfma_f32_16x16x32_bf16(pa, vf, o[et], 0, 0, 0); }
+        __builtin_amdgcn_s_setprio(0);
       }
     }
     asm volatile("s_nop 15\n\ts_nop 15\n\ts_nop 15\n\ts_nop 15" ::: "memory");
```

Result: no change. 1.078 ms (-1.6%).
